# Optimization experiments

Hardware: AMD Instinct MI355X
Metric: run time of the kernel (lower is better)

## Reference

```python
"""One layer of a hybrid decoder trunk with parallel gated token mixers (Griffin-style merge).

Inputs:  x   (BATCH, SEQ, D_MODEL) float32 residual stream
         mem (BATCH, MEM_LEN, D_MODEL) float32 memory tokens
         plus per-layer parameters (leading DEPTH axis) and a final norm gain.
Output:  (BATCH, SEQ, D_MODEL)

Per layer:
  u = RMSNorm(h)
  z = u @ W_in  (single combined projection, columns partitioned among all branches)
  branch A: native sparse attention (compressed / selected top-k gathered / sliding window)
  branch B: Griffin recurrent block: GeLU gate * RG-LRU(causal depthwise conv(x))
  branch C: 4-head cross attention into memory tokens
  h += W_o( sum_b sigmoid(gate_b(u)) * y_b )
  h += W_down( relu(RMSNorm(h) @ W_up)^2 )
Then a final RMSNorm.
"""
import jax, jax.numpy as jnp
from jax import lax
import numpy as np

D_MODEL = 1024
BATCH = 8
SEQ = 2048
DEPTH = 1

MEM_LEN = 256
HEAD_DIM = 64
NSA_HEADS = 16
NSA_KV_GROUPS = 4
NSA_HPG = NSA_HEADS // NSA_KV_GROUPS
CMP_LEN = 32
CMP_STRIDE = 16
CMP_HIDDEN = 256
SEL_BLOCK = 64
SEL_TOPK = 8
WINDOW = 512
Q_BLOCK = 128
ROPE_THETA = 500000.0
ROPE_DIM = HEAD_DIM // 4
RNN_WIDTH = D_MODEL
RNN_BLOCKS = 16
RNN_BLOCK_DIM = RNN_WIDTH // RNN_BLOCKS
CONV_WIDTH = 4
RGLRU_C = 8.0
XATTN_HEADS = 4
XATTN_WIDTH = XATTN_HEADS * HEAD_DIM
D_FF = 4 * D_MODEL
N_BRANCHES = 3
RMS_EPS = 1e-6

NSA_Q = NSA_HEADS * HEAD_DIM
NSA_KV = NSA_KV_GROUPS * HEAD_DIM
NSA_GATES = NSA_HEADS * 3
IN_WIDTHS = (NSA_Q, NSA_KV, NSA_KV, NSA_KV, NSA_KV, NSA_KV, NSA_KV, NSA_GATES,
             RNN_WIDTH, RNN_WIDTH, XATTN_WIDTH, N_BRANCHES * D_MODEL)
D_IN = sum(IN_WIDTHS)


def rms_norm(x, g):
    xf = x.astype(jnp.float32)
    y = xf * lax.rsqrt(jnp.mean(xf * xf, axis=-1, keepdims=True) + RMS_EPS)
    return (y * g.astype(jnp.float32)).astype(x.dtype)


def masked_softmax(s, mask):
    s = jnp.where(mask, s.astype(jnp.float32), -jnp.inf)
    m = jnp.max(s, axis=-1, keepdims=True)
    m = jnp.where(jnp.isfinite(m), m, 0.0)
    e = jnp.exp(s - m)
    return e / jnp.maximum(jnp.sum(e, axis=-1, keepdims=True), 1e-30)


def rope_tables(pos):
    inv = 1.0 / (ROPE_THETA ** (jnp.arange(0, ROPE_DIM, 2, dtype=jnp.float32) / ROPE_DIM))
    ang = pos.astype(jnp.float32)[:, None] * inv[None, :]
    return jnp.cos(ang), jnp.sin(ang)


def apply_partial_rope(x, cos, sin):
    half = ROPE_DIM // 2
    xf = x.astype(jnp.float32)
    x1 = xf[..., :half]
    x2 = xf[..., half:ROPE_DIM]
    out = jnp.concatenate([x1 * cos - x2 * sin, x2 * cos + x1 * sin, xf[..., ROPE_DIM:]], axis=-1)
    return out.astype(x.dtype)


def cmp_to_sel_weights(n_cmp, n_sel):
    c0 = np.arange(n_cmp)[:, None] * CMP_STRIDE
    s0 = np.arange(n_sel)[None, :] * SEL_BLOCK
    ov = np.clip(np.minimum(c0 + CMP_LEN, s0 + SEL_BLOCK) - np.maximum(c0, s0), 0, None)
    return (ov / CMP_LEN).astype(np.float32)


def compress_blocks(kv, pos_emb, w1, w2):
    B, G, S, hd = kv.shape
    n_cmp = (S - CMP_LEN) // CMP_STRIDE + 1
    idx = jnp.arange(n_cmp)[:, None] * CMP_STRIDE + jnp.arange(CMP_LEN)[None, :]
    blocks = kv[:, :, idx, :] + pos_emb
    flat = blocks.reshape(B, G, n_cmp, CMP_LEN * hd)
    return jax.nn.gelu(flat @ w1) @ w2


def nsa_mixer(q, k_c, v_c, k_s, v_s, k_w, v_w, gates):
    """q (B,G,Hg,S,hd); k_c/v_c (B,G,n_cmp,hd); k_s,v_s,k_w,v_w (B,G,S,hd); gates (B,G,Hg,S,3)."""
    B, G, Hg, S, hd = q.shape
    n_cmp = k_c.shape[2]
    n_sel = S // SEL_BLOCK
    n_top = min(SEL_TOPK, n_sel)
    nq = S // Q_BLOCK
    scale = HEAD_DIM ** -0.5
    c2s = jnp.asarray(cmp_to_sel_weights(n_cmp, n_sel))
    cmp_end = jnp.arange(n_cmp) * CMP_STRIDE + (CMP_LEN - 1)
    ks_blocks = k_s.reshape(B, G, n_sel, SEL_BLOCK, hd)
    vs_blocks = v_s.reshape(B, G, n_sel, SEL_BLOCK, hd)
    kw_pad = jnp.pad(k_w, ((0, 0), (0, 0), (WINDOW, 0), (0, 0)))
    vw_pad = jnp.pad(v_w, ((0, 0), (0, 0), (WINDOW, 0), (0, 0)))
    bi = jnp.arange(B)[:, None, None, None]
    gi = jnp.arange(G)[None, :, None, None]
    blk_ids = jnp.arange(n_sel)

    def block(args):
        i, q_b, g_b = args
        t = i * Q_BLOCK + jnp.arange(Q_BLOCK)
        s_c = jnp.einsum('bghqd,bgnd->bghqn', q_b, k_c) * scale
        p_c = masked_softmax(s_c, cmp_end[None, :] <= t[:, None])
        o_c = jnp.einsum('bghqn,bgnd->bghqd', p_c.astype(q_b.dtype), v_c)
        imp = jnp.einsum('bghqn,ns->bgqs', p_c, c2s)
        cur = (t // SEL_BLOCK)[:, None]
        forced = (blk_ids == 0) | (blk_ids == cur) | (blk_ids == cur - 1)
        future = blk_ids * SEL_BLOCK > t[:, None]
        imp = jnp.where(forced, jnp.inf, jnp.where(future, -jnp.inf, imp))
        _, idx = lax.top_k(imp, n_top)
        k_g = ks_blocks[bi, gi, idx]
        v_g = vs_blocks[bi, gi, idx]
        key_pos = (idx[..., None] * SEL_BLOCK + jnp.arange(SEL_BLOCK)).reshape(B, G, 1, Q_BLOCK, n_top * SEL_BLOCK)
        s_s = jnp.einsum('bghqd,bgqkld->bghqkl', q_b, k_g).reshape(B, G, Hg, Q_BLOCK, n_top * SEL_BLOCK) * scale
        p_s = masked_softmax(s_s, key_pos <= t[:, None])
        o_s = jnp.einsum('bghqkl,bgqkld->bghqd',
                         p_s.astype(q_b.dtype).reshape(B, G, Hg, Q_BLOCK, n_top, SEL_BLOCK), v_g)
        start = i * Q_BLOCK
        k_b = lax.dynamic_slice_in_dim(kw_pad, start, Q_BLOCK + WINDOW, axis=2)
        v_b = lax.dynamic_slice_in_dim(vw_pad, start, Q_BLOCK + WINDOW, axis=2)
        w_pos = start - WINDOW + jnp.arange(Q_BLOCK + WINDOW)
        mask_w = (w_pos[None, :] <= t[:, None]) & (w_pos[None, :] > t[:, None] - WINDOW)
        s_w = jnp.einsum('bghqd,bgkd->bghqk', q_b, k_b) * scale
        p_w = masked_softmax(s_w, mask_w)
        o_w = jnp.einsum('bghqk,bgkd->bghqd', p_w.astype(q_b.dtype), v_b)
        return g_b[..., 0:1] * o_c + g_b[..., 1:2] * o_s + g_b[..., 2:3] * o_w

    q_blocks = jnp.moveaxis(q.reshape(B, G, Hg, nq, Q_BLOCK, hd), 3, 0)
    g_blocks = jnp.moveaxis(gates.reshape(B, G, Hg, nq, Q_BLOCK, 3), 3, 0)
    out = lax.map(block, (jnp.arange(nq), q_blocks, g_blocks))
    out = jnp.moveaxis(out, 0, 3).reshape(B, G, Hg, S, hd)
    return out.transpose(0, 3, 1, 2, 4).reshape(B, S, G * Hg * hd)


def causal_depthwise_conv(x, w, b):
    S = x.shape[1]
    xp = jnp.pad(x, ((0, 0), (CONV_WIDTH - 1, 0), (0, 0)))
    y = b
    for k in range(CONV_WIDTH):
        y = y + xp[:, k:k + S, :] * w[k]
    return y


def rg_lru(xr, w_a, b_a, w_i, b_i, lam):
    B, S, C = xr.shape
    xb = xr.reshape(B, S, RNN_BLOCKS, RNN_BLOCK_DIM)
    r = jax.nn.sigmoid(jnp.einsum('bsnk,nkj->bsnj', xb, w_a).reshape(B, S, C) + b_a)
    gi = jax.nn.sigmoid(jnp.einsum('bsnk,nkj->bsnj', xb, w_i).reshape(B, S, C) + b_i)
    log_a = -RGLRU_C * r.astype(jnp.float32) * jax.nn.softplus(-lam.astype(jnp.float32))
    a = jnp.exp(log_a)
    mult = jnp.sqrt(-jnp.expm1(2.0 * log_a))
    u = mult * (gi * xr).astype(jnp.float32)

    def combine(c1, c2):
        a1, b1 = c1
        a2, b2 = c2
        return a1 * a2, a2 * b1 + b2

    _, h = lax.associative_scan(combine, (a, u), axis=1)
    return h.astype(xr.dtype)


def cross_attention(q_x, mem, g_mem, w_mem_kv, w_xo):
    B, S, _ = q_x.shape
    M = mem.shape[1]
    q = q_x.reshape(B, S, XATTN_HEADS, HEAD_DIM)
    kv = (rms_norm(mem, g_mem) @ w_mem_kv).reshape(B, M, 2, XATTN_HEADS, HEAD_DIM)
    s = jnp.einsum('bshd,bmhd->bhsm', q, kv[:, :, 0]) * (HEAD_DIM ** -0.5)
    p = jax.nn.softmax(s.astype(jnp.float32), axis=-1).astype(q.dtype)
    o = jnp.einsum('bhsm,bmhd->bshd', p, kv[:, :, 1]).reshape(B, S, XATTN_WIDTH)
    return o @ w_xo


def setup_inputs(seed: int = 0) -> dict:
    key = jax.random.key(seed)
    ks = jax.random.split(key, 32)
    L = DEPTH

    def nrm(k, shape, fan_in):
        return jax.random.normal(k, shape, jnp.float32) * (fan_in ** -0.5)

    def gain(k, shape):
        return 1.0 + 0.02 * jax.random.normal(k, shape, jnp.float32)

    def small(k, shape):
        return 0.02 * jax.random.normal(k, shape, jnp.float32)

    u = jax.random.uniform(ks[20], (L, RNN_WIDTH), jnp.float32, 0.9, 0.999) ** (1.0 / RGLRU_C)
    rg_lambda = jnp.log(u) - jnp.log1p(-u)
    return {
        "x": jax.random.normal(ks[0], (BATCH, SEQ, D_MODEL), jnp.float32),
        "mem": jax.random.normal(ks[1], (BATCH, MEM_LEN, D_MODEL), jnp.float32),
        "g_mix": gain(ks[2], (L, D_MODEL)),
        "w_in": nrm(ks[3], (L, D_MODEL, D_IN), D_MODEL),
        "cmp_pos_k": small(ks[4], (L, CMP_LEN, HEAD_DIM)),
        "cmp_pos_v": small(ks[5], (L, CMP_LEN, HEAD_DIM)),
        "w_cmp_k1": nrm(ks[6], (L, CMP_LEN * HEAD_DIM, CMP_HIDDEN), CMP_LEN * HEAD_DIM),
        "w_cmp_k2": nrm(ks[7], (L, CMP_HIDDEN, HEAD_DIM), CMP_HIDDEN),
        "w_cmp_v1": nrm(ks[8], (L, CMP_LEN * HEAD_DIM, CMP_HIDDEN), CMP_LEN * HEAD_DIM),
        "w_cmp_v2": nrm(ks[9], (L, CMP_HIDDEN, HEAD_DIM), CMP_HIDDEN),
        "conv_w": nrm(ks[10], (L, CONV_WIDTH, RNN_WIDTH), CONV_WIDTH),
        "conv_b": small(ks[11], (L, RNN_WIDTH)),
        "w_rg_a": nrm(ks[12], (L, RNN_BLOCKS, RNN_BLOCK_DIM, RNN_BLOCK_DIM), RNN_BLOCK_DIM),
        "b_rg_a": small(ks[13], (L, RNN_WIDTH)),
        "w_rg_i": nrm(ks[14], (L, RNN_BLOCKS, RNN_BLOCK_DIM, RNN_BLOCK_DIM), RNN_BLOCK_DIM),
        "b_rg_i": small(ks[15], (L, RNN_WIDTH)),
        "rg_lambda": rg_lambda,
        "g_mem": gain(ks[16], (L, D_MODEL)),
        "w_mem_kv": nrm(ks[17], (L, D_MODEL, 2 * XATTN_WIDTH), D_MODEL),
        "w_xo": nrm(ks[18], (L, XATTN_WIDTH, D_MODEL), XATTN_WIDTH),
        "w_o": nrm(ks[19], (L, D_MODEL, D_MODEL), D_MODEL),
        "g_mlp": gain(ks[21], (L, D_MODEL)),
        "w_up": nrm(ks[22], (L, D_MODEL, D_FF), D_MODEL),
        "w_down": nrm(ks[23], (L, D_FF, D_MODEL), D_FF),
        "g_final": gain(ks[24], (D_MODEL,)),
    }


def reference(x, mem, g_mix, w_in, cmp_pos_k, cmp_pos_v, w_cmp_k1, w_cmp_k2, w_cmp_v1, w_cmp_v2,
              conv_w, conv_b, w_rg_a, b_rg_a, w_rg_i, b_rg_i, rg_lambda, g_mem, w_mem_kv, w_xo,
              w_o, g_mlp, w_up, w_down, g_final):
    B, S, D = x.shape
    G, Hg, hd = NSA_KV_GROUPS, NSA_HPG, HEAD_DIM
    offsets = np.cumsum(IN_WIDTHS)[:-1].tolist()
    cos, sin = rope_tables(jnp.arange(S))
    n_cmp = (S - CMP_LEN) // CMP_STRIDE + 1
    cos_c, sin_c = rope_tables(jnp.arange(n_cmp) * CMP_STRIDE + (CMP_LEN - 1))

    def to_groups(t):
        return t.reshape(B, S, G, hd).transpose(0, 2, 1, 3)

    h = x
    for l in range(DEPTH):
        u = rms_norm(h, g_mix[l])
        z = u @ w_in[l]
        (q_n, kc_raw, vc_raw, k_s, v_s, k_w, v_w, nsa_g,
         x_rnn, g_rnn, q_x, merge_g) = jnp.split(z, offsets, axis=-1)

        q = q_n.reshape(B, S, G, Hg, hd).transpose(0, 2, 3, 1, 4)
        q = apply_partial_rope(q, cos, sin)
        k_s = apply_partial_rope(to_groups(k_s), cos, sin)
        k_w = apply_partial_rope(to_groups(k_w), cos, sin)
        k_c = compress_blocks(to_groups(kc_raw), cmp_pos_k[l], w_cmp_k1[l], w_cmp_k2[l])
        k_c = apply_partial_rope(k_c, cos_c, sin_c)
        v_c = compress_blocks(to_groups(vc_raw), cmp_pos_v[l], w_cmp_v1[l], w_cmp_v2[l])
        nsa_gates = jax.nn.sigmoid(nsa_g).reshape(B, S, G, Hg, 3).transpose(0, 2, 3, 1, 4)
        y_nsa = nsa_mixer(q, k_c, v_c, k_s, to_groups(v_s), k_w, to_groups(v_w), nsa_gates)

        xc = causal_depthwise_conv(x_rnn, conv_w[l], conv_b[l])
        hr = rg_lru(xc, w_rg_a[l], b_rg_a[l], w_rg_i[l], b_rg_i[l], rg_lambda[l])
        y_rnn = jax.nn.gelu(g_rnn) * hr

        y_x = cross_attention(q_x, mem, g_mem[l], w_mem_kv[l], w_xo[l])

        gm = jax.nn.sigmoid(merge_g).reshape(B, S, N_BRANCHES, D)
        y = gm[:, :, 0] * y_nsa + gm[:, :, 1] * y_rnn + gm[:, :, 2] * y_x
        h = h + y @ w_o[l]

        v = rms_norm(h, g_mlp[l])
        h = h + jnp.square(jax.nn.relu(v @ w_up[l])) @ w_down[l]

    return rms_norm(h, g_final)
```

## Files before the change

kernel.hip:

```cpp
#include <hip/hip_runtime.h>
#include <hip/hip_cooperative_groups.h>
#include <cstdint>
#include <cstdio>
namespace cg = cooperative_groups;

#ifndef MULTI
#define MULTI 0
#endif

typedef unsigned short bf16_t;
typedef short bf16x8 __attribute__((ext_vector_type(8)));
typedef float f32x4 __attribute__((ext_vector_type(4)));
typedef __bf16 bfv2 __attribute__((ext_vector_type(2)));
typedef float f32x2 __attribute__((ext_vector_type(2)));
typedef unsigned u32x4 __attribute__((ext_vector_type(4)));
typedef unsigned u32x2 __attribute__((ext_vector_type(2)));
#define DEV __device__ __forceinline__
DEV int opaque_tid() { int t = threadIdx.x; asm volatile("" : "+v"(t)); return t; }
#define MFMA16(a, b, c) __builtin_amdgcn_mfma_f32_16x16x32_bf16((a), (b), (c), 0, 0, 0)

constexpr int T = 16384, S = 2048;
constexpr int ZW = 4480;
constexpr int C_Q = 0, C_KC = 1024, C_VC = 1280, C_KS = 1536, C_KW = 1792, C_XR = 2048, C_GR = 3072, C_QX = 4096, C_G = 4352;
constexpr int NCMP = 127;
constexpr int NCROWS = 4064;

constexpr size_t O_WTA = 0;
constexpr size_t O_WTB = O_WTA + (size_t)4992 * 1024 * 2;
constexpr size_t O_WTUP = O_WTB + (size_t)3072 * 1024 * 2;
constexpr size_t O_WTDN = O_WTUP + (size_t)4096 * 1024 * 2;
constexpr size_t O_WTO = O_WTDN + (size_t)4096 * 1024 * 2;
constexpr size_t O_WTXO = O_WTO + (size_t)1024 * 1024 * 2;
constexpr size_t O_WTMKV = O_WTXO + (size_t)1024 * 256 * 2;
constexpr size_t O_WTCK1 = O_WTMKV + (size_t)512 * 1024 * 2;
constexpr size_t O_WTCV1 = O_WTCK1 + (size_t)256 * 2048 * 2;
constexpr size_t O_WAT = O_WTCV1 + (size_t)256 * 2048 * 2;
constexpr size_t O_WIT = O_WAT + (size_t)16 * 64 * 64 * 2;
constexpr size_t O_ROPEC = O_WIT + (size_t)16 * 64 * 64 * 2;
constexpr size_t O_ROPES = O_ROPEC + (size_t)2048 * 8 * 4;
constexpr size_t O_MEMN = O_ROPES + (size_t)2048 * 8 * 4;
constexpr size_t O_MEMK = O_MEMN + (size_t)2048 * 1024 * 2;
constexpr size_t O_MEMVT = O_MEMK + (size_t)2048 * 256 * 2;
constexpr size_t O_HIDK = O_MEMVT + (size_t)2048 * 256 * 2;
constexpr size_t O_HIDV = O_HIDK + (size_t)4096 * 256 * 2;
constexpr size_t O_KC = O_HIDV + (size_t)4096 * 256 * 2;
constexpr size_t O_VCT = O_KC + (size_t)32 * 128 * 64 * 2;
constexpr size_t O_AUX_END = O_VCT + (size_t)32 * 64 * 128 * 2;
static_assert(O_AUX_END <= (size_t)64 << 20, "aux overflow");
constexpr size_t MiB = (size_t)1 << 20;
constexpr size_t W_U = 0, W_ZA = 32 * MiB, W_VST = 172 * MiB, W_VWT = 180 * MiB, W_YX = 188 * MiB, W_Y = 220 * MiB;
constexpr size_t W_H = 32 * MiB, W_VN = 0, W_HID = 96 * MiB;

struct Params {
    const float *x, *mem, *g_mix, *w_in, *cpk, *cpv, *wk1, *wk2, *wv1, *wv2, *conv_w, *conv_b, *w_a, *b_a, *w_i, *b_i, *lam,
        *g_mem, *w_mkv, *w_xo, *w_o, *g_mlp, *w_up, *w_down, *g_final;
    float* out;
    char* ws;
};

DEV float bf2f(bf16_t h) { return __uint_as_float(((unsigned)h) << 16); }
DEV unsigned pk2(float lo, float hi) { f32x2 v = {lo, hi}; bfv2 b = __builtin_convertvector(v, bfv2); return __builtin_bit_cast(unsigned, b); }
DEV bf16_t f2bf(float f) { return (bf16_t)(pk2(f, 0.f) & 0xffffu); }
DEV float lo_f(unsigned u) { return __uint_as_float(u << 16); }
DEV float hi_f(unsigned u) { return __uint_as_float(u & 0xffff0000u); }
DEV float sigm(float x) { return __builtin_amdgcn_rcpf(1.f + __expf(-x)); }
DEV float gelu_t(float x) {
    float y = 0.7978845608028654f * (x + 0.044715f * x * x * x);
    float e = __expf(2.f * y);
    float th = 1.f - 2.f * __builtin_amdgcn_rcpf(1.f + e);
    return 0.5f * x * (1.f + th);
}
DEV float wave_sum(float v) {
#pragma unroll
    for (int o = 32; o >= 1; o >>= 1) v += __shfl_xor(v, o);
    return v;
}

DEV int map_col(int mapid, int r) {
    if (mapid == 0) return r;
    if (mapid == 1) {
        if (r < 1536) return r;
        if (r < 1792) return 1536 + (r - 1536);
        if (r < 2048) return 2048 + (r - 1792);
        if (r < 3072) return 2608 + (r - 2048);
        if (r < 4096) return 3632 + (r - 3072);
        if (r < 4352) return 4656 + (r - 4096);
        if (r < 4400) return 2560 + (r - 4352);
        if (r < 4480) return -1;
        if (r < 4736) return 1792 + (r - 4480);
        return 2304 + (r - 4736);
    }
    int pn = r / 96, rem = r - pn * 96, wc = rem / 48, rem2 = rem - wc * 48, gidx = rem2 >> 4, cc = rem2 & 15;
    return 4912 + gidx * 1024 + pn * 32 + wc * 16 + cc;
}

DEV void transpose_tile(const float* __restrict__ src, int ld, bf16_t* __restrict__ dst, int K, int r0, int k0, int mapid, char* smem, int nblk = 0) {
    float* sm = (float*)smem;
    const int tid = threadIdx.x, lane = tid & 63, w = tid >> 6;
    __syncthreads();
    const int sc = map_col(mapid, r0 + lane);
#pragma unroll
    for (int i = 0; i < 16; ++i) {
        int kk = w + 4 * i;
        float v = sc >= 0 ? src[(size_t)(k0 + kk) * ld + sc] : 0.f;
        sm[kk * 65 + lane] = v;
    }
    __syncthreads();
    const int rr = tid >> 2, kq = (tid & 3) * 16;
    unsigned o[8];
#pragma unroll
    for (int e = 0; e < 8; ++e) o[e] = pk2(sm[(kq + 2 * e) * 65 + rr], sm[(kq + 2 * e + 1) * 65 + rr]);
    uint4* dp = nblk ? (uint4*)(dst + (size_t)(k0 >> 6) * nblk * 64 + (size_t)(r0 + rr) * 64 + kq) : (uint4*)(dst + (size_t)(r0 + rr) * K + k0 + kq);
    dp[0] = make_uint4(o[0], o[1], o[2], o[3]);
    dp[1] = make_uint4(o[4], o[5], o[6], o[7]);
}

template <bool OUTF32>
DEV void rownorm(const float* __restrict__ src, const float* __restrict__ g, bf16_t* dstb, float* dstf, int row, bool blk = false) {
    const int lane = threadIdx.x & 63;
    const float4* sp = (const float4*)(src + (size_t)row * 1024);
    float4 v[4];
    float ss = 0.f;
#pragma unroll
    for (int i = 0; i < 4; ++i) { v[i] = sp[lane + 64 * i]; ss += v[i].x * v[i].x + v[i].y * v[i].y + v[i].z * v[i].z + v[i].w * v[i].w; }
    ss = wave_sum(ss);
    const float r = rsqrtf(ss * (1.0f / 1024.0f) + 1e-6f);
#pragma unroll
    for (int i = 0; i < 4; ++i) {
        float4 gg = ((const float4*)g)[lane + 64 * i];
        float a = v[i].x * r * gg.x, b = v[i].y * r * gg.y, c = v[i].z * r * gg.z, d = v[i].w * r * gg.w;
        if (OUTF32) ((float4*)(dstf + (size_t)row * 1024))[lane + 64 * i] = make_float4(a, b, c, d);
        else if (blk) { const int col = 4 * (lane + 64 * i); *(uint2*)(dstb + (size_t)(col >> 6) * ((size_t)16384 * 64) + (size_t)row * 64 + (col & 63)) = make_uint2(pk2(a, b), pk2(c, d)); }
        else ((uint2*)(dstb + (size_t)row * 1024))[lane + 64 * i] = make_uint2(pk2(a, b), pk2(c, d));
    }
}

DEV void rope_job(float* ct, float* st, int job) {
    const int e = job * 256 + threadIdx.x;
    const int pos = e >> 3, i = e & 7;
    const double inv = exp(-(double)i * 0.125 * 13.122363377404328);
    const double ang = (double)pos * inv;
    const double kq = rint(ang * 0.6366197723675814);
    const double r = ang - kq * 1.5707963267948966;
    const double r2 = r * r;
    const double sn = r * (1.0 + r2 * (-1.0 / 6 + r2 * (1.0 / 120 + r2 * (-1.0 / 5040 + r2 * (1.0 / 362880 + r2 * (-1.0 / 39916800 + r2 * (1.0 / 6227020800.0)))))));
    const double cs = 1.0 + r2 * (-0.5 + r2 * (1.0 / 24 + r2 * (-1.0 / 720 + r2 * (1.0 / 40320 + r2 * (-1.0 / 3628800 + r2 * (1.0 / 479001600.0))))));
    const int q = ((int)kq) & 3;
    double s_, c_;
    if (q == 0) { s_ = sn; c_ = cs; } else if (q == 1) { s_ = cs; c_ = -sn; } else if (q == 2) { s_ = -sn; c_ = -cs; } else { s_ = -cs; c_ = sn; }
    ct[e] = (float)c_; st[e] = (float)s_;
}

struct ALPlain {
    const bf16_t* A; int lda; int ks;
    const char* base; unsigned off0;
    DEV void init(int row0, int lrow, int lk) { base = (const char*)(A + (size_t)row0 * lda); off0 = (unsigned)(lrow * lda + lk) * 2u; }
    DEV u32x4 load(int i, int k0) const { return *(const u32x4*)(base + (off0 + (unsigned)(i * 64 * lda) + (unsigned)(k0 >> 6) * (unsigned)(ks * 2))); }
    DEV u32x4 fix(int, const u32x4& v, int) const { return v; }
};
struct ALCmp {
    const bf16_t* ZA; const float* spos; int colbase;
    unsigned roff[4]; int lk_;
    DEV void init(int row0, int lrow, int lk) {
        lk_ = lk;
#pragma unroll
        for (int i = 0; i < 4; ++i) {
            const int row = row0 + lrow + 32 * i;
            const int bg = row / NCMP, n = row - bg * NCMP, b = bg >> 2, g = bg & 3;
            roff[i] = row < NCROWS ? (unsigned)(((b * S + 16 * n) * ZW + colbase + g * 64 + lk) * 2) : 0xffffffffu;
        }
    }
    DEV u32x4 load(int i, int k0) const {
        if (roff[i] == 0xffffffffu) return (u32x4){0u, 0u, 0u, 0u};
        return *(const u32x4*)((const char*)ZA + (roff[i] + (unsigned)((k0 >> 6) * ZW * 2)));
    }
    DEV u32x4 fix(int i, const u32x4& v, int k0) const {
        if (roff[i] == 0xffffffffu) return v;
        const float4 p0 = *(const float4*)(spos + k0 + lk_), p1 = *(const float4*)(spos + k0 + lk_ + 4);
        u32x4 o;
        o.x = pk2(lo_f(v.x) + p0.x, hi_f(v.x) + p0.y); o.y = pk2(lo_f(v.y) + p0.z, hi_f(v.y) + p0.w);
        o.z = pk2(lo_f(v.z) + p1.x, hi_f(v.z) + p1.y); o.w = pk2(lo_f(v.w) + p1.z, hi_f(v.w) + p1.w);
        return o;
    }
};

template <int TM, int TN, bool SWAP, class AL, class EP>
DEV void gemm_tile(AL al, const bf16_t* __restrict__ Bt, int ldb, int bks, int K, int pm, int pn, const EP& ep, char* smem) {
    constexpr int BM = TM * 32, BN = TN * 32, NA = TM, NBB = TN;
    bf16_t* sA = (bf16_t*)smem;
    bf16_t* sB = sA + BM * 72;
    const int tid = opaque_tid(), wid = tid >> 6, lane = tid & 63, wr = wid >> 1, wc = wid & 1, fr = lane & 15, fq = lane >> 4;
    f32x4 acc[TM][TN];
#pragma unroll
    for (int m = 0; m < TM; ++m)
#pragma unroll
        for (int n = 0; n < TN; ++n) acc[m][n] = (f32x4){0.f, 0.f, 0.f, 0.f};
    const int lrow = tid >> 3, lk = (tid & 7) * 8;
    u32x4 ra[NA], rb[NBB];
    al.init(pm * BM, lrow, lk);
    const char* bbase = (const char*)(Bt + (size_t)(pn * BN) * ldb);
    const unsigned boff = (unsigned)(lrow * ldb + lk) * 2u;
#pragma unroll
    for (int i = 0; i < NA; ++i) ra[i] = al.load(i, 0);
#pragma unroll
    for (int i = 0; i < NBB; ++i) rb[i] = *(const u32x4*)(bbase + (boff + (unsigned)(i * 64 * ldb)));
    int nk = K >> 6;
    asm volatile("" : "+s"(nk));
    bf16_t* sWa = sA + lrow * 72 + lk;
    bf16_t* sWb = sB + lrow * 72 + lk;
    const bf16_t* sAr = sA + (wr * TM * 16 + fr) * 72 + fq * 8;
    const bf16_t* sBr = sB + (wc * TN * 16 + fr) * 72 + fq * 8;
#pragma unroll 1
    for (int kt = 0; kt < nk; ++kt) {
        __syncthreads();
#pragma unroll
        for (int i = 0; i < NA; ++i) *(u32x4*)(sWa + (32 * i) * 72) = al.fix(i, ra[i], kt * 64);
#pragma unroll
        for (int i = 0; i < NBB; ++i) *(u32x4*)(sWb + (32 * i) * 72) = rb[i];
        __syncthreads();
        if (kt + 1 < nk) {
            const int k0 = (kt + 1) * 64;
#pragma unroll
            for (int i = 0; i < NA; ++i) ra[i] = al.load(i, k0);
#pragma unroll
            for (int i = 0; i < NBB; ++i) rb[i] = *(const u32x4*)(bbase + (boff + (unsigned)(i * 64 * ldb) + (unsigned)(k0 >> 6) * (unsigned)(bks * 2)));
        }
        __builtin_amdgcn_sched_barrier(0);
        __builtin_amdgcn_s_setprio(1);
#pragma unroll
        for (int ks = 0; ks < 2; ++ks) {
            bf16x8 bfr[TN];
#pragma unroll
            for (int n = 0; n < TN; ++n) bfr[n] = *(const bf16x8*)(sBr + (n * 16) * 72 + ks * 32);
#pragma unroll
            for (int m = 0; m < TM; ++m) {
                const bf16x8 af = *(const bf16x8*)(sAr + (m * 16) * 72 + ks * 32);
#pragma unroll
                for (int n = 0; n < TN; ++n) acc[m][n] = SWAP ? MFMA16(bfr[n], af, acc[m][n]) : MFMA16(af, bfr[n], acc[m][n]);
            }
        }
        __builtin_amdgcn_s_setprio(0);
    }
    ep.run(acc, pm * BM + wr * TM * 16, pn * BN + wc * TN * 16, fr, fq);
}

DEV uint2 pk4(const f32x4& a) { return make_uint2(pk2(a[0], a[1]), pk2(a[2], a[3])); }

template <bool SWAP>
struct EpiZA {
    bf16_t *ZA, *VST, *VWT; const float *ropec, *ropes;
    DEV void run(f32x4 (&acc)[8][4], int R0, int C0, int fr, int fq) const {
#pragma unroll
        for (int n = 0; n < 4; ++n) {
            const int col0 = C0 + n * 16;
#pragma unroll
            for (int m = 0; m < 8; ++m) {
                f32x4 a = acc[m][n];
                if (!SWAP) {
                    const int r = R0 + m * 16 + 4 * fq;
                    int c = col0 - 4480 + fr;
                    bf16_t* dst = (c < 256) ? VST : VWT;
                    c &= 255;
                    const int g = c >> 6, d = c & 63, b = r >> 11, t = r & 2047;
                    *(uint2*)(dst + ((size_t)((b * 4 + g) * 64 + d)) * S + t) = pk4(a);
                } else {
                    const int row = R0 + m * 16 + fr;
                    const bool rope = (col0 < 1024 || (col0 >= 1536 && col0 < 2048)) && ((col0 & 63) == 0);
                    if (rope) {
                        const int t = row & 2047, i0 = 4 * (fq & 1);
                        const float4 cs = *(const float4*)(ropec + t * 8 + i0), sn = *(const float4*)(ropes + t * 8 + i0);
                        const float c4[4] = {cs.x, cs.y, cs.z, cs.w}, s4[4] = {sn.x, sn.y, sn.z, sn.w};
#pragma unroll
                        for (int j = 0; j < 4; ++j) {
                            const float pr = __shfl_xor(a[j], 32);
                            a[j] = (fq & 2) ? (a[j] * c4[j] + pr * s4[j]) : (a[j] * c4[j] - pr * s4[j]);
                        }
                    }
                    if (col0 >= C_G) {
#pragma unroll
                        for (int j = 0; j < 4; ++j) a[j] = sigm(a[j]);
                    }
                    *(uint2*)(ZA + (size_t)row * ZW + col0 + 4 * fq) = pk4(a);
                }
            }
        }
    }
};
template <bool SWAP>
struct EpiMemKV {
    bf16_t *MK, *MVT;
    DEV void run(f32x4 (&acc)[8][4], int R0, int C0, int fr, int fq) const {
#pragma unroll
        for (int n = 0; n < 4; ++n)
#pragma unroll
            for (int m = 0; m < 8; ++m) {
                if (SWAP) {
                    const int c = C0 + n * 16 + 4 * fq, r = R0 + m * 16 + fr;
                    const int h = (c >> 6) & 3, d = c & 63, b = r >> 8, mm = r & 255;
                    *(uint2*)(MK + ((size_t)(b * 4 + h) * 256 + mm) * 64 + d) = pk4(acc[m][n]);
                } else {
                    const int c = C0 + n * 16 + fr, r = R0 + m * 16 + 4 * fq;
                    const int h = (c >> 6) & 3, d = c & 63, b = r >> 8, mm = r & 255;
                    *(uint2*)(MVT + ((size_t)(b * 4 + h) * 64 + d) * 256 + mm) = pk4(acc[m][n]);
                }
            }
    }
};
struct EpiHid {
    bf16_t* H;
    DEV void run(f32x4 (&acc)[4][4], int R0, int C0, int fr, int fq) const {
#pragma unroll
        for (int n = 0; n < 4; ++n)
#pragma unroll
            for (int m = 0; m < 4; ++m) {
                const int c = C0 + n * 16 + 4 * fq, r = R0 + m * 16 + fr;
                f32x4 a = acc[m][n];
#pragma unroll
                for (int j = 0; j < 4; ++j) a[j] = gelu_t(a[j]);
                if (r < NCROWS) *(uint2*)(H + (size_t)r * 256 + c) = pk4(a);
            }
    }
};
template <int ACT>
struct EpiBf {
    bf16_t* O; int ldo;
    DEV void run(f32x4 (&acc)[8][4], int R0, int C0, int fr, int fq) const {
#pragma unroll
        for (int n = 0; n < 4; ++n)
#pragma unroll
            for (int m = 0; m < 8; ++m) {
                const int c = C0 + n * 16 + 4 * fq, r = R0 + m * 16 + fr;
                f32x4 a = acc[m][n];
                if (ACT == 1) {
#pragma unroll
                    for (int j = 0; j < 4; ++j) { const float v = fmaxf(a[j], 0.f); a[j] = v * v; }
                }
                if (ACT == 1) *(uint2*)(O + (size_t)(c >> 6) * ((size_t)16384 * 64) + (size_t)r * 64 + (c & 63)) = pk4(a);
                else *(uint2*)(O + (size_t)r * ldo + c) = pk4(a);
            }
    }
};
struct EpiRes {
    const float* R; float* O;
    DEV void run(f32x4 (&acc)[8][4], int R0, int C0, int fr, int fq) const {
#pragma unroll
        for (int n = 0; n < 4; ++n)
#pragma unroll
            for (int m = 0; m < 8; ++m) {
                const size_t o = (size_t)(R0 + m * 16 + fr) * 1024 + C0 + n * 16 + 4 * fq;
                const f32x4 r = *(const f32x4*)(R + o);
                *(f32x4*)(O + o) = r + acc[m][n];
            }
    }
};
struct EpiMerge {
    const bf16_t *ZA, *YX; bf16_t* Y;
    DEV void run(f32x4 (&acc)[8][3], int R0, int C0, int fr, int fq) const {
        const int ch = (C0 / 48) * 16 + 4 * fq;
#pragma unroll
        for (int m = 0; m < 8; ++m) {
            const size_t row = (size_t)(R0 + m * 16 + fr);
            const uint2 a = *(const uint2*)(ZA + row * ZW + C_Q + ch), b = *(const uint2*)(ZA + row * ZW + C_GR + ch), c = *(const uint2*)(YX + row * 1024 + ch);
            f32x4 y;
            y[0] = sigm(acc[m][0][0]) * lo_f(a.x) + sigm(acc[m][1][0]) * lo_f(b.x) + sigm(acc[m][2][0]) * lo_f(c.x);
            y[1] = sigm(acc[m][0][1]) * hi_f(a.x) + sigm(acc[m][1][1]) * hi_f(b.x) + sigm(acc[m][2][1]) * hi_f(c.x);
            y[2] = sigm(acc[m][0][2]) * lo_f(a.y) + sigm(acc[m][1][2]) * lo_f(b.y) + sigm(acc[m][2][2]) * lo_f(c.y);
            y[3] = sigm(acc[m][0][3]) * hi_f(a.y) + sigm(acc[m][1][3]) * hi_f(b.y) + sigm(acc[m][2][3]) * hi_f(c.y);
            *(uint2*)(Y + (size_t)(ch >> 6) * ((size_t)16384 * 64) + row * 64 + (ch & 63)) = pk4(y);
        }
    }
};

DEV bool tile_map(int idx, int NT, int& pm, int& pn) {
    const int x = idx & 7, pl = (idx >> 3) & 7, pmid = (idx >> 6) & 7, st = idx >> 9;
    pm = pmid * 8 + x;
    pn = st * 8 + pl;
    return pn < NT;
}
DEV int tile_count(int NT) { return ((NT + 7) / 8) * 512; }

DEV void cmp2_job(const Params& P, int job) {
    char* aux = (char*)P.out;
    const int lane = threadIdx.x & 63, w = threadIdx.x >> 6;
    const int wj = job * 4 + w;
    const int which = wj >= NCROWS ? 1 : 0;
    const int r = wj - which * NCROWS;
    const int bg = r / NCMP, n = r - bg * NCMP;
    const bf16_t* hid = (const bf16_t*)(aux + (which ? O_HIDV : O_HIDK)) + (size_t)r * 256;
    const float* w2 = which ? P.wv2 : P.wk2;
    float acc = 0.f;
#pragma unroll 8
    for (int k = 0; k < 256; ++k) acc += bf2f(hid[k]) * w2[k * 64 + lane];
    if (!which) {
        const int pos = 16 * n + 31, i = lane & 7;
        const float cs = ((const float*)(aux + O_ROPEC))[pos * 8 + i], sn = ((const float*)(aux + O_ROPES))[pos * 8 + i];
        const float pr = __shfl_xor(acc, 8);
        float o = acc;
        if (lane < 16) o = (lane & 8) ? (acc * cs + pr * sn) : (acc * cs - pr * sn);
        bf16_t* KC = (bf16_t*)(aux + O_KC);
        KC[((size_t)bg * 128 + n) * 64 + lane] = f2bf(o);
        if (n == NCMP - 1) KC[((size_t)bg * 128 + 127) * 64 + lane] = 0;
    } else {
        bf16_t* VCT = (bf16_t*)(aux + O_VCT);
        VCT[((size_t)bg * 64 + lane) * 128 + n] = f2bf(acc);
        if (n == NCMP - 1) VCT[((size_t)bg * 64 + lane) * 128 + 127] = 0;
    }
}

DEV void rnn_job(const Params& P, int job, char* smem, bool dry) {
    char* aux = (char*)P.out;
    bf16_t* ZA = (bf16_t*)(P.ws + W_ZA);
    const int b = job >> 6, n = (job >> 2) & 15, ct = job & 3;
    bf16_t* sX = (bf16_t*)smem;
    float* sXf = (float*)(smem + 9216);
    float* sCw = (float*)(smem + 9216 + 16640);
    float* sSum = (float*)(smem + 9216 + 16640 + 1280);
    bf16_t* sRaw = (bf16_t*)(smem + 9216 + 16640 + 1280 + 2048);
    const int tid = opaque_tid(), w = tid >> 6, lane = tid & 63, fr = lane & 15, fq = lane >> 4;
    const bf16_t* WAT = (const bf16_t*)(aux + O_WAT) + n * 4096;
    const bf16_t* WIT = (const bf16_t*)(aux + O_WIT) + n * 4096;
    bf16x8 wa[2], wi[2];
#pragma unroll
    for (int ks = 0; ks < 2; ++ks) {
        wa[ks] = *(const bf16x8*)(WAT + (16 * ct + fr) * 64 + 32 * ks + 8 * fq);
        wi[ks] = *(const bf16x8*)(WIT + (16 * ct + fr) * 64 + 32 * ks + 8 * fq);
    }
    const int c = n * 64 + 16 * ct + fr;
    const float ba = P.b_a[c], bi = P.b_i[c], cl = -8.0f * log1pf(__expf(-P.lam[c]));
    float carry = 0.f;
    __syncthreads();
    for (int i = tid; i < 320; i += 256) sCw[i] = (i < 256) ? P.conv_w[(i >> 6) * 1024 + n * 64 + (i & 63)] : P.conv_b[n * 64 + (i & 63)];
    const int lt = tid >> 2, cg = (tid & 3) * 16;
    const bf16_t* xbase = ZA + (size_t)(b * S) * ZW + C_XR + n * 64 + cg;
    bf16_t* sRaw2 = sRaw + 67 * 72;
    u32x4 xm0, xm1, xh0 = {0u, 0u, 0u, 0u}, xh1 = {0u, 0u, 0u, 0u};
    { const u32x4* xp = (const u32x4*)(xbase + (size_t)lt * ZW); xm0 = xp[0]; xm1 = xp[1]; }
    *(u32x4*)(sRaw + (lt + 3) * 72 + cg) = xm0; *(u32x4*)(sRaw + (lt + 3) * 72 + cg + 8) = xm1;
    if (tid < 12) { *(u32x4*)(sRaw + lt * 72 + cg) = xh0; *(u32x4*)(sRaw + lt * 72 + cg + 8) = xh1; }
    { const u32x4* xp = (const u32x4*)(xbase + (size_t)(64 + lt) * ZW); xm0 = xp[0]; xm1 = xp[1];
      if (tid < 12) { const u32x4* hp = (const u32x4*)(xbase + (size_t)(61 + lt) * ZW); xh0 = hp[0]; xh1 = hp[1]; } }
    __syncthreads();
#pragma unroll 1
    for (int chunk = 0; chunk < 32; ++chunk) {
        const int tc = chunk * 64;
        const bf16_t* rawc = (chunk & 1) ? sRaw2 : sRaw;
        bf16_t* rawn = (chunk & 1) ? sRaw : sRaw2;
        bf16_t gv[4];
#pragma unroll
        for (int j = 0; j < 4; ++j) gv[j] = ZA[(size_t)(b * S + tc + 16 * w + 4 * fq + j) * ZW + C_GR + n * 64 + 16 * ct + fr];
        {
            float xv[16];
#pragma unroll
            for (int e4 = 0; e4 < 4; ++e4) { const float4 bb = *(const float4*)(sCw + 256 + cg + 4 * e4); xv[4 * e4] = bb.x; xv[4 * e4 + 1] = bb.y; xv[4 * e4 + 2] = bb.z; xv[4 * e4 + 3] = bb.w; }
#pragma unroll
            for (int k = 0; k < 4; ++k) {
                const u32x4 v0 = *(const u32x4*)(rawc + (lt + k) * 72 + cg), v1 = *(const u32x4*)(rawc + (lt + k) * 72 + cg + 8);
                const unsigned u[8] = {v0.x, v0.y, v0.z, v0.w, v1.x, v1.y, v1.z, v1.w};
#pragma unroll
                for (int e4 = 0; e4 < 4; ++e4) {
                    const float4 wv = *(const float4*)(sCw + k * 64 + cg + 4 * e4);
                    xv[4 * e4] += wv.x * lo_f(u[2 * e4]);
                    xv[4 * e4 + 1] += wv.y * hi_f(u[2 * e4]);
                    xv[4 * e4 + 2] += wv.z * lo_f(u[2 * e4 + 1]);
                    xv[4 * e4 + 3] += wv.w * hi_f(u[2 * e4 + 1]);
                }
            }
            if ((tid & 3) == ct) {
#pragma unroll
                for (int e = 0; e < 16; ++e) sXf[lt * 17 + e] = xv[e];
            }
            u32x4 o0 = {pk2(xv[0], xv[1]), pk2(xv[2], xv[3]), pk2(xv[4], xv[5]), pk2(xv[6], xv[7])};
            u32x4 o1 = {pk2(xv[8], xv[9]), pk2(xv[10], xv[11]), pk2(xv[12], xv[13]), pk2(xv[14], xv[15])};
            *(u32x4*)(sX + lt * 72 + cg) = o0;
            *(u32x4*)(sX + lt * 72 + cg + 8) = o1;
        }
        __syncthreads();
        f32x4 R = (f32x4){0.f, 0.f, 0.f, 0.f}, I = (f32x4){0.f, 0.f, 0.f, 0.f};
#pragma unroll
        for (int ks = 0; ks < 2; ++ks) {
            const bf16x8 af = *(const bf16x8*)(sX + (16 * w + fr) * 72 + 32 * ks + 8 * fq);
            R = MFMA16(af, wa[ks], R); I = MFMA16(af, wi[ks], I);
        }
        if (chunk + 1 < 32) {
            *(u32x4*)(rawn + (lt + 3) * 72 + cg) = xm0; *(u32x4*)(rawn + (lt + 3) * 72 + cg + 8) = xm1;
            if (tid < 12) { *(u32x4*)(rawn + lt * 72 + cg) = xh0; *(u32x4*)(rawn + lt * 72 + cg + 8) = xh1; }
        }
        float hl[4], pc[4];
        float h = 0.f, pcum = 1.f;
#pragma unroll
        for (int j = 0; j < 4; ++j) {
            const float xcv = sXf[(16 * w + 4 * fq + j) * 17 + fr];
            const float rg = sigm(R[j] + ba), gi = sigm(I[j] + bi);
            const float la = rg * cl;
            const float a_ = __expf(la);
            const float mult = sqrtf(fmaxf(1.f - a_ * a_, 0.f));
            const float u = mult * gi * xcv;
            h = a_ * h + u; pcum *= a_;
            hl[j] = h; pc[j] = pcum;
        }
        float A = pcum, H = h;
        float A1 = __shfl_up(A, 16), H1 = __shfl_up(H, 16);
        if (fq >= 1) { H = A * H1 + H; A = A * A1; }
        float A2 = __shfl_up(A, 32), H2 = __shfl_up(H, 32);
        if (fq >= 2) { H = A * H2 + H; A = A * A2; }
        float Ax = __shfl_up(A, 16), Hx = __shfl_up(H, 16);
        const float Ae = fq == 0 ? 1.f : Ax, He = fq == 0 ? 0.f : Hx;
        if (fq == 3) { sSum[w * 16 + fr] = A; sSum[64 + w * 16 + fr] = H; }
        __syncthreads();
        if (chunk + 2 < 32) {
            const u32x4* xp = (const u32x4*)(xbase + (size_t)(tc + 128 + lt) * ZW); xm0 = xp[0]; xm1 = xp[1];
            if (tid < 12) { const u32x4* hp = (const u32x4*)(xbase + (size_t)(tc + 125 + lt) * ZW); xh0 = hp[0]; xh1 = hp[1]; }
        }
        float cin = carry, mycin = 0.f;
#pragma unroll
        for (int ww = 0; ww < 4; ++ww) {
            if (ww == w) mycin = cin;
            cin = sSum[ww * 16 + fr] * cin + sSum[64 + ww * 16 + fr];
        }
        carry = cin;
        const float sq = Ae * mycin + He;
#pragma unroll
        for (int j = 0; j < 4; ++j) {
            const float hfin = hl[j] + pc[j] * sq;
            const size_t grow = (size_t)(b * S + tc + 16 * w + 4 * fq + j);
            bf16_t* op = dry ? ((bf16_t*)(P.ws + W_YX) + grow * 1024 + n * 64 + 16 * ct + fr) : (ZA + grow * ZW + C_GR + n * 64 + 16 * ct + fr);
            *op = f2bf(gelu_t(bf2f(gv[j])) * hfin);
        }
    }
}

constexpr float EXPC = 0.125f * 1.4426950408889634f;
struct AttnAcc { f32x4 o[4][2]; float m[2], l[2]; };
DEV void attn_init(AttnAcc& a) {
#pragma unroll
    for (int d = 0; d < 4; ++d)
#pragma unroll
        for (int q = 0; q < 2; ++q) a.o[d][q] = (f32x4){0.f, 0.f, 0.f, 0.f};
    a.m[0] = a.m[1] = -INFINITY; a.l[0] = a.l[1] = 0.f;
}
DEV bf16x8 mk8(unsigned a, unsigned b, unsigned c, unsigned d) { u32x4 u = {a, b, c, d}; return __builtin_bit_cast(bf16x8, u); }

template <class MF>
DEV void attn_step(const bf16_t* sK, const bf16_t* sVt, int vstride, const bf16x8 (&qf)[2][2], AttnAcc& st, const MF& mf, int fr, int fq) {
    f32x4 s[4][2];
#pragma unroll
    for (int kt = 0; kt < 4; ++kt) {
        s[kt][0] = (f32x4){0.f, 0.f, 0.f, 0.f}; s[kt][1] = (f32x4){0.f, 0.f, 0.f, 0.f};
#pragma unroll
        for (int ks = 0; ks < 2; ++ks) {
            const bf16x8 kf = *(const bf16x8*)(sK + (16 * kt + fr) * 72 + 32 * ks + 8 * fq);
            s[kt][0] = MFMA16(kf, qf[0][ks], s[kt][0]);
            s[kt][1] = MFMA16(kf, qf[1][ks], s[kt][1]);
        }
    }
#pragma unroll
    for (int qt = 0; qt < 2; ++qt) {
        float mx = -INFINITY;
#pragma unroll
        for (int kt = 0; kt < 4; ++kt)
#pragma unroll
            for (int j = 0; j < 4; ++j) {
                const float v = mf(qt, 16 * kt + 4 * fq + j) ? s[kt][qt][j] : -INFINITY;
                s[kt][qt][j] = v; mx = fmaxf(mx, v);
            }
        mx = fmaxf(mx, __shfl_xor(mx, 16)); mx = fmaxf(mx, __shfl_xor(mx, 32));
        const float mn = fmaxf(st.m[qt], mx);
        float alpha = 1.f, msub = 0.f;
        if (mn != -INFINITY) { alpha = __builtin_amdgcn_exp2f((st.m[qt] - mn) * EXPC); msub = mn; }
        st.m[qt] = mn;
        float ps = 0.f;
#pragma unroll
        for (int kt = 0; kt < 4; ++kt)
#pragma unroll
            for (int j = 0; j < 4; ++j) { const float p = __builtin_amdgcn_exp2f((s[kt][qt][j] - msub) * EXPC); s[kt][qt][j] = p; ps += p; }
        st.l[qt] = st.l[qt] * alpha + ps;
#pragma unroll
        for (int dt = 0; dt < 4; ++dt) st.o[dt][qt] *= alpha;
    }
#pragma unroll
    for (int ks = 0; ks < 2; ++ks) {
        bf16x8 pf[2];
#pragma unroll
        for (int qt = 0; qt < 2; ++qt)
            pf[qt] = mk8(pk2(s[2 * ks][qt][0], s[2 * ks][qt][1]), pk2(s[2 * ks][qt][2], s[2 * ks][qt][3]),
                         pk2(s[2 * ks + 1][qt][0], s[2 * ks + 1][qt][1]), pk2(s[2 * ks + 1][qt][2], s[2 * ks + 1][qt][3]));
#pragma unroll
        for (int dt = 0; dt < 4; ++dt) {
            const u32x2 v0 = *(const u32x2*)(sVt + (16 * dt + fr) * vstride + 32 * ks + 4 * fq);
            const u32x2 v1 = *(const u32x2*)(sVt + (16 * dt + fr) * vstride + 32 * ks + 16 + 4 * fq);
            const bf16x8 vf = mk8(v0.x, v0.y, v1.x, v1.y);
            st.o[dt][0] = MFMA16(vf, pf[0], st.o[dt][0]);
            st.o[dt][1] = MFMA16(vf, pf[1], st.o[dt][1]);
        }
    }
}
DEV void attn_step_fast(const bf16_t* sK, const bf16_t* sVt, const bf16x8 (&qf)[2][2], AttnAcc& st, const float (&bitoff)[2], int fr, int fq) {
    f32x4 s[4][2];
#pragma unroll
    for (int kt = 0; kt < 4; ++kt) {
        s[kt][0] = (f32x4){0.f, 0.f, 0.f, 0.f}; s[kt][1] = (f32x4){0.f, 0.f, 0.f, 0.f};
#pragma unroll
        for (int ks = 0; ks < 2; ++ks) {
            const bf16x8 kf = *(const bf16x8*)(sK + (16 * kt + fr) * 72 + 32 * ks + 8 * fq);
            s[kt][0] = MFMA16(kf, qf[0][ks], s[kt][0]);
            s[kt][1] = MFMA16(kf, qf[1][ks], s[kt][1]);
        }
    }
#pragma unroll
    for (int qt = 0; qt < 2; ++qt) {
        float mx = fmaxf(fmaxf(s[0][qt][0], s[0][qt][1]), fmaxf(s[0][qt][2], s[0][qt][3]));
#pragma unroll
        for (int kt = 1; kt < 4; ++kt) mx = fmaxf(mx, fmaxf(fmaxf(s[kt][qt][0], s[kt][qt][1]), fmaxf(s[kt][qt][2], s[kt][qt][3])));
        mx = fmaxf(mx, __shfl_xor(mx, 16)); mx = fmaxf(mx, __shfl_xor(mx, 32));
        const float mn = fmaxf(st.m[qt], mx);
        const float alpha = __builtin_amdgcn_exp2f((st.m[qt] - mn) * EXPC);
        st.m[qt] = mn;
        const float off = bitoff[qt] - mn * EXPC;
        float ps = 0.f;
#pragma unroll
        for (int kt = 0; kt < 4; ++kt)
#pragma unroll
            for (int j = 0; j < 4; ++j) { const float p = __builtin_amdgcn_exp2f(fmaf(s[kt][qt][j], EXPC, off)); s[kt][qt][j] = p; ps += p; }
        st.l[qt] = st.l[qt] * alpha + ps;
#pragma unroll
        for (int dt = 0; dt < 4; ++dt) st.o[dt][qt] *= alpha;
    }
#pragma unroll
    for (int ks = 0; ks < 2; ++ks) {
        bf16x8 pf[2];
#pragma unroll
        for (int qt = 0; qt < 2; ++qt)
            pf[qt] = mk8(pk2(s[2 * ks][qt][0], s[2 * ks][qt][1]), pk2(s[2 * ks][qt][2], s[2 * ks][qt][3]),
                         pk2(s[2 * ks + 1][qt][0], s[2 * ks + 1][qt][1]), pk2(s[2 * ks + 1][qt][2], s[2 * ks + 1][qt][3]));
#pragma unroll
        for (int dt = 0; dt < 4; ++dt) {
            const u32x2 v0 = *(const u32x2*)(sVt + (16 * dt + fr) * 72 + 32 * ks + 4 * fq);
            const u32x2 v1 = *(const u32x2*)(sVt + (16 * dt + fr) * 72 + 32 * ks + 16 + 4 * fq);
            const bf16x8 vf = mk8(v0.x, v0.y, v1.x, v1.y);
            st.o[dt][0] = MFMA16(vf, pf[0], st.o[dt][0]);
            st.o[dt][1] = MFMA16(vf, pf[1], st.o[dt][1]);
        }
    }
}
DEV void attn_fold_out(bf16_t* const (&op)[2], const AttnAcc& st, const float (&gate)[2]) {
#pragma unroll
    for (int qt = 0; qt < 2; ++qt) {
        float l = st.l[qt];
        l += __shfl_xor(l, 16); l += __shfl_xor(l, 32);
        const float sc = gate[qt] * __builtin_amdgcn_rcpf(fmaxf(l, 1e-30f));
#pragma unroll
        for (int dt = 0; dt < 4; ++dt) {
            const uint2 pv = *(const uint2*)(op[qt] + 16 * dt);
            f32x4 r = st.o[dt][qt] * sc;
            r[0] += lo_f(pv.x); r[1] += hi_f(pv.x); r[2] += lo_f(pv.y); r[3] += hi_f(pv.y);
            *(uint2*)(op[qt] + 16 * dt) = make_uint2(pk2(r[0], r[1]), pk2(r[2], r[3]));
        }
    }
}
DEV void attn_fold(f32x4 (&tot)[4][2], const AttnAcc& st, const float (&gate)[2]) {
#pragma unroll
    for (int qt = 0; qt < 2; ++qt) {
        float l = st.l[qt];
        l += __shfl_xor(l, 16); l += __shfl_xor(l, 32);
        const float sc = gate[qt] * __builtin_amdgcn_rcpf(fmaxf(l, 1e-30f));
#pragma unroll
        for (int dt = 0; dt < 4; ++dt) tot[dt][qt] += st.o[dt][qt] * sc;
    }
}
DEV void ld64(u32x4 (&r)[2], const bf16_t* src, size_t sstride, int tid) {
#pragma unroll
    for (int i = 0; i < 2; ++i) { const int c = tid + 256 * i; r[i] = *(const u32x4*)(src + (size_t)(c >> 3) * sstride + (c & 7) * 8); }
}
DEV void st64(bf16_t* dst, const u32x4 (&r)[2], int tid) {
#pragma unroll
    for (int i = 0; i < 2; ++i) { const int c = tid + 256 * i; *(u32x4*)(dst + (c >> 3) * 72 + (c & 7) * 8) = r[i]; }
}

#define OUTP(QT) ((dry ? (bf16_t*)(P.ws + W_YX) + (size_t)(b * S + tq[QT]) * 1024 : ZA + (size_t)(b * S + tq[QT]) * ZW + C_Q) + head * 64 + 4 * fq)
#define LOAD_GATE(G2, BR) float G2[2]; { G2[0] = bf2f(ZA[(size_t)(b * S + tq[0]) * ZW + C_G + head * 3 + (BR)]); G2[1] = bf2f(ZA[(size_t)(b * S + tq[1]) * ZW + C_G + head * 3 + (BR)]); }
struct MaskAll { DEV bool operator()(int, int) const { return true; } };
struct MaskSel { unsigned bit[2]; int t[2]; int k0; DEV bool operator()(int qt, int kk) const { return bit[qt] && (k0 + kk <= t[qt]); } };
struct MaskWin { int t[2]; int k0; DEV bool operator()(int qt, int kk) const { const int k = k0 + kk; return k <= t[qt] && k > t[qt] - 512; } };

DEV void xattn_job(const Params& P, int job, char* smem, bool dry) {
    char* aux = (char*)P.out;
    bf16_t* ZA = (bf16_t*)(P.ws + W_ZA);
    const int qb = job & 15, h = (job >> 4) & 3, b = job >> 6;
    bf16_t* sK = (bf16_t*)smem;
    bf16_t* sVt = sK + 64 * 72;
    const int tid = opaque_tid(), w = tid >> 6, lane = tid & 63, fr = lane & 15, fq = lane >> 4;
    const int t0 = qb * 128 + w * 32;
    bf16x8 qf[2][2];
#pragma unroll
    for (int qt = 0; qt < 2; ++qt)
#pragma unroll
        for (int ks = 0; ks < 2; ++ks) qf[qt][ks] = *(const bf16x8*)(ZA + (size_t)(b * S + t0 + 16 * qt + fr) * ZW + C_QX + h * 64 + 32 * ks + 8 * fq);
    const bf16_t* MK = (const bf16_t*)(aux + O_MEMK) + (size_t)(b * 4 + h) * 256 * 64;
    const bf16_t* MVT = (const bf16_t*)(aux + O_MEMVT) + (size_t)(b * 4 + h) * 64 * 256;
    AttnAcc st; attn_init(st);
    u32x4 rk[2], rv[2];
    ld64(rk, MK, 64, tid); ld64(rv, MVT, 256, tid);
#pragma unroll 1
    for (int jb = 0; jb < 4; ++jb) {
        __syncthreads();
        st64(sK, rk, tid); st64(sVt, rv, tid);
        __syncthreads();
        if (jb + 1 < 4) { ld64(rk, MK + (size_t)(jb + 1) * 64 * 64, 64, tid); ld64(rv, MVT + (jb + 1) * 64, 256, tid); }
        __builtin_amdgcn_sched_barrier(0);
        { const float z2[2] = {0.f, 0.f}; attn_step_fast(sK, sVt, qf, st, z2, fr, fq); }
    }
    f32x4 tot[4][2];
#pragma unroll
    for (int dt = 0; dt < 4; ++dt) { tot[dt][0] = (f32x4){0.f, 0.f, 0.f, 0.f}; tot[dt][1] = (f32x4){0.f, 0.f, 0.f, 0.f}; }
    const float one[2] = {1.f, 1.f};
    attn_fold(tot, st, one);
#pragma unroll
    for (int qt = 0; qt < 2; ++qt)
#pragma unroll
        for (int dt = 0; dt < 4; ++dt)
            *(uint2*)((dry ? (bf16_t*)(P.ws + W_Y) + (size_t)(b * S + t0 + 16 * qt + fr) * 1024 : ZA + (size_t)(b * S + t0 + 16 * qt + fr) * ZW + C_QX) + h * 64 + 16 * dt + 4 * fq) =
                make_uint2(pk2(tot[dt][qt][0], tot[dt][qt][1]), pk2(tot[dt][qt][2], tot[dt][qt][3]));
}

DEV void nsa_job(const Params& P, int job, char* smem, bool dry) {
    char* aux = (char*)P.out;
    bf16_t* ZA = (bf16_t*)(P.ws + W_ZA);
    const int bg = job & 31, qb = 63 - (job >> 5), b = bg >> 2, g = bg & 3, t0 = qb * 32;
    bf16_t* sK = (bf16_t*)smem;
    bf16_t* sVt = (bf16_t*)(smem + 18432);
    float* sImp = (float*)(smem + 18432 + 17408);
    unsigned* sSel = (unsigned*)(smem + 18432 + 17408 + 16384);
    const int tid = opaque_tid(), w = tid >> 6, lane = tid & 63, fr = lane & 15, fq = lane >> 4;
    const int head = g * 4 + w;
    int tq[2];
    bf16x8 qf[2][2];
#pragma unroll
    for (int qt = 0; qt < 2; ++qt) {
        tq[qt] = t0 + 16 * qt + fr;
        const bf16_t* rowp = ZA + (size_t)(b * S + tq[qt]) * ZW;
#pragma unroll
        for (int ks = 0; ks < 2; ++ks) qf[qt][ks] = *(const bf16x8*)(rowp + C_Q + head * 64 + 32 * ks + 8 * fq);
    }
    f32x4 tot[4][2];
#pragma unroll
    for (int dt = 0; dt < 4; ++dt) { tot[dt][0] = (f32x4){0.f, 0.f, 0.f, 0.f}; tot[dt][1] = (f32x4){0.f, 0.f, 0.f, 0.f}; }

    {
        const bf16_t* KC = (const bf16_t*)(aux + O_KC) + (size_t)bg * 128 * 64;
        const bf16_t* VCT = (const bf16_t*)(aux + O_VCT) + (size_t)bg * 64 * 128;
        __syncthreads();
#pragma unroll
        for (int i = 0; i < 4; ++i) {
            const int c = tid + 256 * i;
            { const int r = c >> 3, k = (c & 7) * 8; *(u32x4*)(sK + r * 72 + k) = *(const u32x4*)(KC + r * 64 + k); }
            { const int r = c >> 4, k = (c & 15) * 8; *(u32x4*)(sVt + r * 136 + k) = *(const u32x4*)(VCT + r * 128 + k); }
        }
        __syncthreads();
#pragma unroll
        for (int qt = 0; qt < 2; ++qt) {
            const float g0 = bf2f(ZA[(size_t)(b * S + tq[qt]) * ZW + C_G + head * 3 + 0]);
            f32x4 s[8];
#pragma unroll
            for (int kt = 0; kt < 8; ++kt) {
                s[kt] = (f32x4){0.f, 0.f, 0.f, 0.f};
#pragma unroll
                for (int ks = 0; ks < 2; ++ks) {
                    const bf16x8 kf = *(const bf16x8*)(sK + (16 * kt + fr) * 72 + 32 * ks + 8 * fq);
                    s[kt] = MFMA16(kf, qf[qt][ks], s[kt]);
                }
            }
            float mx = -INFINITY;
#pragma unroll
            for (int kt = 0; kt < 8; ++kt)
#pragma unroll
                for (int j = 0; j < 4; ++j) {
                    const int n = 16 * kt + 4 * fq + j;
                    const float v = (n < NCMP && 16 * n + 31 <= tq[qt]) ? s[kt][j] : -INFINITY;
                    s[kt][j] = v; mx = fmaxf(mx, v);
                }
            mx = fmaxf(mx, __shfl_xor(mx, 16)); mx = fmaxf(mx, __shfl_xor(mx, 32));
            const float msub = (mx == -INFINITY) ? 0.f : mx;
            float ps = 0.f;
#pragma unroll
            for (int kt = 0; kt < 8; ++kt)
#pragma unroll
                for (int j = 0; j < 4; ++j) { const float p = __builtin_amdgcn_exp2f((s[kt][j] - msub) * EXPC); s[kt][j] = p; ps += p; }
            ps += __shfl_xor(ps, 16); ps += __shfl_xor(ps, 32);
            const float inv = __builtin_amdgcn_rcpf(fmaxf(ps, 1e-30f));
            float bprev = 0.f;
#pragma unroll
            for (int kt = 0; kt < 8; ++kt) {
                s[kt] *= inv;
                const float a = s[kt][0] + s[kt][1] + s[kt][2] + 0.5f * s[kt][3];
                const float bq = 0.5f * s[kt][3];
                const float x = __shfl(bq, (lane + 48) & 63);
                const float y = __shfl(bprev, (lane + 48) & 63);
                sImp[(w * 32 + 16 * qt + fr) * 32 + 4 * kt + fq] = a + (fq > 0 ? x : y);
                bprev = bq;
            }
#pragma unroll
            for (int ks = 0; ks < 4; ++ks) {
                const f32x4 pa = s[2 * ks] * g0, pb = s[2 * ks + 1] * g0;
                const bf16x8 pf = mk8(pk2(pa[0], pa[1]), pk2(pa[2], pa[3]), pk2(pb[0], pb[1]), pk2(pb[2], pb[3]));
#pragma unroll
                for (int dt = 0; dt < 4; ++dt) {
                    const u32x2 v0 = *(const u32x2*)(sVt + (16 * dt + fr) * 136 + 32 * ks + 4 * fq);
                    const u32x2 v1 = *(const u32x2*)(sVt + (16 * dt + fr) * 136 + 32 * ks + 16 + 4 * fq);
                    tot[dt][qt] = MFMA16(mk8(v0.x, v0.y, v1.x, v1.y), pf, tot[dt][qt]);
                }
            }
            __builtin_amdgcn_sched_barrier(0);
        }
    }
#pragma unroll
    for (int qt = 0; qt < 2; ++qt) {
        bf16_t* op = (dry ? (bf16_t*)(P.ws + W_YX) + (size_t)(b * S + tq[qt]) * 1024 : ZA + (size_t)(b * S + tq[qt]) * ZW + C_Q) + head * 64 + 4 * fq;
#pragma unroll
        for (int dt = 0; dt < 4; ++dt) *(uint2*)(op + 16 * dt) = pk4(tot[dt][qt]);
    }
    __syncthreads();
    {
        float myv[4];
#pragma unroll
        for (int i = 0; i < 4; ++i) {
            const int pidx = tid + 256 * i, q = pidx >> 5, m = pidx & 31;
            const int t = t0 + q, cur = t >> 6;
            const float sum = ((sImp[(0 * 32 + q) * 32 + m] + sImp[(1 * 32 + q) * 32 + m]) + sImp[(2 * 32 + q) * 32 + m]) + sImp[(3 * 32 + q) * 32 + m];
            const bool forced = (m == 0) || (m == cur) || (m == cur - 1);
            const bool future = m * 64 > t;
            myv[i] = forced ? INFINITY : (future ? -INFINITY : sum);
        }
        if (tid == 0) sSel[32] = 0u;
        __syncthreads();
#pragma unroll
        for (int i = 0; i < 4; ++i) { const int pidx = tid + 256 * i; sImp[pidx] = myv[i]; }
        __syncthreads();
        unsigned wun = 0u;
#pragma unroll
        for (int i = 0; i < 4; ++i) {
            const int pidx = tid + 256 * i, q = pidx >> 5, m = pidx & 31;
            const float v = myv[i];
            int rank = 0;
#pragma unroll
            for (int m2 = 0; m2 < 32; ++m2) {
                const float o = sImp[q * 32 + m2];
                rank += (o > v || (o == v && m2 < m)) ? 1 : 0;
            }
            const bool selb = (rank < 8) && (v > -INFINITY);
            const unsigned long long bal = __ballot(selb);
            const unsigned mk = (unsigned)(bal >> (32 * (lane >> 5)));
            if ((lane & 31) == 0) sSel[q] = mk;
            wun |= (unsigned)bal | (unsigned)(bal >> 32);
        }
        if (lane == 0) atomicOr(&sSel[32], wun);
    }
    __syncthreads();
    const unsigned uni = sSel[32];
    const int jmax = (t0 + 31) >> 6;
    {
        AttnAcc st; attn_init(st);
        const bf16_t* Kb = ZA + (size_t)(b * S) * ZW + C_KS + g * 64;
        const bf16_t* Vb = (const bf16_t*)(P.ws + W_VST) + (size_t)bg * 64 * S;
        unsigned rem = uni & ((2u << jmax) - 1u);
        u32x4 rk[2], rv[2];
        if (rem) { const int j0 = __builtin_ctz(rem); ld64(rk, Kb + (size_t)(j0 * 64) * ZW, ZW, tid); ld64(rv, Vb + j0 * 64, S, tid); }
#pragma unroll 1
        while (rem) {
            const int jb = __builtin_ctz(rem);
            rem &= rem - 1u;
            __syncthreads();
            st64(sK, rk, tid); st64(sVt, rv, tid);
            __syncthreads();
            if (rem) { const int jn = __builtin_ctz(rem); ld64(rk, Kb + (size_t)(jn * 64) * ZW, ZW, tid); ld64(rv, Vb + jn * 64, S, tid); }
            __builtin_amdgcn_sched_barrier(0);
            if (jb * 64 + 63 <= t0) {
                const float bo[2] = {((sSel[fr] >> jb) & 1u) ? 0.f : -INFINITY, ((sSel[16 + fr] >> jb) & 1u) ? 0.f : -INFINITY};
                attn_step_fast(sK, sVt, qf, st, bo, fr, fq);
            } else {
                MaskSel mf; mf.bit[0] = (sSel[fr] >> jb) & 1u; mf.bit[1] = (sSel[16 + fr] >> jb) & 1u; mf.t[0] = tq[0]; mf.t[1] = tq[1]; mf.k0 = jb * 64;
                attn_step(sK, sVt, 72, qf, st, mf, fr, fq);
            }
        }
        { LOAD_GATE(g1, 1) bf16_t* const op2[2] = {OUTP(0), OUTP(1)}; attn_fold_out(op2, st, g1); }
    }
    {
        AttnAcc st; attn_init(st);
        const bf16_t* Kb = ZA + (size_t)(b * S) * ZW + C_KW + g * 64;
        const bf16_t* Vb = (const bf16_t*)(P.ws + W_VWT) + (size_t)bg * 64 * S;
#pragma unroll
        for (int qt = 0; qt < 2; ++qt) {
            const int npad = 511 - tq[qt];
            if (npad > 0) { st.m[qt] = 0.f; st.l[qt] = (fq == 0) ? (float)npad : 0.f; }
        }
        int jlo = t0 - 511; jlo = jlo < 0 ? 0 : (jlo >> 6);
        u32x4 rk[2], rv[2];
        ld64(rk, Kb + (size_t)(jlo * 64) * ZW, ZW, tid); ld64(rv, Vb + jlo * 64, S, tid);
#pragma unroll 1
        for (int jb = jlo; jb <= jmax; ++jb) {
            __syncthreads();
            st64(sK, rk, tid); st64(sVt, rv, tid);
            __syncthreads();
            if (jb < jmax) { ld64(rk, Kb + (size_t)((jb + 1) * 64) * ZW, ZW, tid); ld64(rv, Vb + (jb + 1) * 64, S, tid); }
            __builtin_amdgcn_sched_barrier(0);
            if (jb * 64 + 63 <= t0 && jb * 64 > t0 + 31 - 512) {
                const float z2[2] = {0.f, 0.f};
                attn_step_fast(sK, sVt, qf, st, z2, fr, fq);
            } else {
                MaskWin mf; mf.t[0] = tq[0]; mf.t[1] = tq[1]; mf.k0 = jb * 64;
                attn_step(sK, sVt, 72, qf, st, mf, fr, fq);
            }
        }
        { LOAD_GATE(g2, 2) bf16_t* const op2[2] = {OUTP(0), OUTP(1)}; attn_fold_out(op2, st, g2); }
    }
}


#define XB_TMO      128
#define XB_XCNT(j)  (256  + 64 * (j))
#define XB_XSUB(j)  (1280 + 64 * (j))
#define XB_XGEN(j)  (2304 + 64 * (j))
#define XB_TOP      3328
#define XB_TOPGEN   3392
#define XCD_BAR_WORDS 3456
#define XB_SPIN_CAP (1u << 18)
#define LAS __attribute__((address_space(3)))
DEV unsigned xb_ld(unsigned* p) { return __hip_atomic_load(p, __ATOMIC_RELAXED, __HIP_MEMORY_SCOPE_AGENT); }
DEV unsigned xb_add(unsigned* p, unsigned v) { return __hip_atomic_fetch_add(p, v, __ATOMIC_RELAXED, __HIP_MEMORY_SCOPE_AGENT); }
DEV unsigned xb_xcc_id() { return (unsigned)__builtin_amdgcn_s_getreg((3 << 11) | 20) & 0xFu; }
#define XB_SPIN(cond, bar) do { unsigned _sp = 0; while (cond) { __builtin_amdgcn_s_sleep(1); \
    if ((++_sp & 255u) == 0u) { if (xb_ld(&(bar)[XB_TMO])) break; if (_sp > XB_SPIN_CAP) { atomicAdd(&(bar)[XB_TMO], 1u); break; } } } } while (0)
struct XcdBarrier { unsigned* bar; unsigned x; volatile LAS unsigned* st; };
DEV XcdBarrier xcd_barrier_post(unsigned* bar, volatile LAS unsigned* st) {
    XcdBarrier b; b.bar = bar; b.x = xb_xcc_id(); b.st = st;
    if (threadIdx.x == 0) (void)xb_add(&bar[XB_XCNT(b.x)], 1u);
    return b;
}
DEV void xcd_barrier_complete(unsigned* bar, unsigned x, unsigned& nloc, unsigned& nx) {
    const unsigned G = gridDim.x * gridDim.y * gridDim.z;
    unsigned sum, cnt, mine, sp = 0u;
    for (;;) {
        sum = 0u; cnt = 0u; mine = 0u;
#pragma unroll
        for (unsigned j = 0; j < 16; ++j) { const unsigned c = xb_ld(&bar[XB_XCNT(j)]); sum += c; cnt += (c > 0u) ? 1u : 0u; mine = (j == x) ? c : mine; }
        if (sum == G) break;
        __builtin_amdgcn_s_sleep(1);
        if ((++sp & 255u) == 0u) { if (xb_ld(&bar[XB_TMO])) break; if (sp > XB_SPIN_CAP) { atomicAdd(&bar[XB_TMO], 1u); break; } }
    }
    nloc = mine > 0u ? mine : 1u; nx = cnt > 0u ? cnt : 1u;
}
DEV void xcd_barrier(const XcdBarrier& b) {
    asm volatile("s_waitcnt vmcnt(0)" ::: "memory");
    __syncthreads();
    if (threadIdx.x == 0) {
        unsigned* bar = b.bar;
        __builtin_amdgcn_s_waitcnt(0);
        unsigned nloc = b.st[0], nx = b.st[1];
        if (nloc == 0u) { xcd_barrier_complete(bar, b.x, nloc, nx); b.st[0] = nloc; b.st[1] = nx; }
        const unsigned old = xb_add(&bar[XB_XSUB(b.x)], 1u);
        const unsigned gen = old / nloc;
        if (old + 1u == (gen + 1u) * nloc) {
            __builtin_amdgcn_fence(__ATOMIC_RELEASE, "agent");
            asm volatile("s_waitcnt vmcnt(0)" ::: "memory");
            const unsigned og = xb_add(&bar[XB_TOP], 1u);
            const unsigned tg = og / nx;
            if (og + 1u == (tg + 1u) * nx) xb_add(&bar[XB_TOPGEN], 1u);
            else XB_SPIN(xb_ld(&bar[XB_TOPGEN]) == tg, bar);
            __builtin_amdgcn_fence(__ATOMIC_ACQUIRE, "agent");
            xb_add(&bar[XB_XGEN(b.x)], 1u);
            asm volatile("s_waitcnt vmcnt(0)" ::: "memory");
        } else {
            XB_SPIN(xb_ld(&bar[XB_XGEN(b.x)]) == gen, bar);
            __builtin_amdgcn_fence(__ATOMIC_ACQUIRE, "agent");
            asm volatile("s_waitcnt vmcnt(0)" ::: "memory");
        }
    }
    __syncthreads();
}
constexpr size_t W_BAR = 252 * MiB;

constexpr int NPHASE = 11;
constexpr int SMEM_BYTES = 55296;

template <int PH, bool DRY = false>
DEV void run_phase(const Params& P, char* smem) {
    const int nb = gridDim.x, bid = blockIdx.x;
    char* aux = (char*)P.out;
    char* ws = P.ws;
    bf16_t* ZA = (bf16_t*)(ws + W_ZA);
    if (PH == 0) {
        for (int job = bid; job < 4800 + 4096 + 512 + 64; job += nb) {
            int j = job;
            if (j < 4800) {
                bool done = false;
#define TR(SRC, LD, DSTOFF, KK, NN, MAP, BLK)                                                                                  \
    if (!done) { const int nrt = (NN) / 64, nt = nrt * ((KK) / 64);                                                              \
        if (j < nt) { transpose_tile((SRC), (LD), (bf16_t*)(aux + (DSTOFF)), (KK), (j % nrt) * 64, (j / nrt) * 64, (MAP), smem, (BLK) ? (NN) : 0); done = true; } else j -= nt; }
                TR(P.w_in, 7984, O_WTA, 1024, 4992, 1, 1)
                TR(P.w_in, 7984, O_WTB, 1024, 3072, 2, 1)
                TR(P.w_up, 4096, O_WTUP, 1024, 4096, 0, 1)
                TR(P.w_down, 1024, O_WTDN, 4096, 1024, 0, 1)
                TR(P.w_o, 1024, O_WTO, 1024, 1024, 0, 1)
                TR(P.w_xo, 1024, O_WTXO, 256, 1024, 0, 0)
                TR(P.w_mkv, 512, O_WTMKV, 1024, 512, 0, 0)
                TR(P.wk1, 256, O_WTCK1, 2048, 256, 0, 0)
                TR(P.wv1, 256, O_WTCV1, 2048, 256, 0, 0)
#undef TR
                if (!done) {
                    if (j < 16) transpose_tile(P.w_a + j * 4096, 64, (bf16_t*)(aux + O_WAT) + j * 4096, 64, 0, 0, 0, smem);
                    else { j -= 16; transpose_tile(P.w_i + j * 4096, 64, (bf16_t*)(aux + O_WIT) + j * 4096, 64, 0, 0, 0, smem); }
                }
                continue;
            }
            j -= 4800;
            if (j < 4096) { rownorm<false>(P.x, P.g_mix, (bf16_t*)(ws + W_U), nullptr, j * 4 + (threadIdx.x >> 6), true); continue; }
            j -= 4096;
            if (j < 512) { rownorm<false>(P.mem, P.g_mem, (bf16_t*)(aux + O_MEMN), nullptr, j * 4 + (threadIdx.x >> 6)); continue; }
            j -= 512;
            rope_job((float*)(aux + O_ROPEC), (float*)(aux + O_ROPES), j);
        }
    } else if (PH == 1) {
        const int nA = tile_count(39);
        for (int job = bid; job < 32 + nA; job += nb) {
            if (job < 32) {
                ALPlain al; al.A = (const bf16_t*)(aux + O_MEMN); al.lda = 1024; al.ks = 64;
                const int pm = job & 7, pn = job >> 3;
                if (pn < 2) { EpiMemKV<true> ep{(bf16_t*)(aux + O_MEMK), (bf16_t*)(aux + O_MEMVT)}; gemm_tile<8, 4, true>(al, (const bf16_t*)(aux + O_WTMKV), 1024, 64, 1024, pm, pn, ep, smem); }
                else { EpiMemKV<false> ep{(bf16_t*)(aux + O_MEMK), (bf16_t*)(aux + O_MEMVT)}; gemm_tile<8, 4, false>(al, (const bf16_t*)(aux + O_WTMKV), 1024, 64, 1024, pm, pn, ep, smem); }
            } else {
                int pm, pn;
                if (!tile_map(job - 32, 39, pm, pn)) continue;
                ALPlain al; al.A = (const bf16_t*)(ws + W_U); al.lda = 64; al.ks = 16384 * 64;
                if (pn < 35) { EpiZA<true> ep{ZA, (bf16_t*)(ws + W_VST), (bf16_t*)(ws + W_VWT), (const float*)(aux + O_ROPEC), (const float*)(aux + O_ROPES)};
                    gemm_tile<8, 4, true>(al, (const bf16_t*)(aux + O_WTA), 64, 4992 * 64, 1024, pm, pn, ep, smem); }
                else { EpiZA<false> ep{ZA, (bf16_t*)(ws + W_VST), (bf16_t*)(ws + W_VWT), (const float*)(aux + O_ROPEC), (const float*)(aux + O_ROPES)};
                    gemm_tile<8, 4, false>(al, (const bf16_t*)(aux + O_WTA), 64, 4992 * 64, 1024, pm, pn, ep, smem); }
            }
        }
    } else if (PH == 2) {
        for (int job = bid; job < 1280; job += nb) {
            if (job < 128) {
                const int j = job, which = j >> 6, pm = (j & 63) >> 1, pn = j & 1;
                float* sPos = (float*)(smem + 36864);
                __syncthreads();
                { const float* pg = which ? P.cpv : P.cpk; const int t8 = threadIdx.x * 8; *(float4*)(sPos + t8) = *(const float4*)(pg + t8); *(float4*)(sPos + t8 + 4) = *(const float4*)(pg + t8 + 4); }
                ALCmp al; al.ZA = ZA; al.spos = sPos; al.colbase = which ? C_VC : C_KC;
                EpiHid ep{(bf16_t*)(aux + (which ? O_HIDV : O_HIDK))};
                gemm_tile<4, 4, true>(al, (const bf16_t*)(aux + (which ? O_WTCV1 : O_WTCK1)), 2048, 64, 2048, pm, pn, ep, smem);
            } else if (job < 640) rnn_job(P, job - 128, smem, DRY);
            else if (job < 1024) xattn_job(P, job - 640, smem, DRY);
            else if (job >= 1152) xattn_job(P, job - 1152 + 384, smem, DRY);
        }
    } else if (PH == 3) {
        for (int job = bid; job < 2032; job += nb) cmp2_job(P, job);
    } else if (PH == 4) {
        for (int job = bid; job < 2048 + 512; job += nb) {
            if (job < 2048) nsa_job(P, job, smem, DRY);
            else if (!DRY) {
                int pm, pn;
                if (!tile_map(job - 2048, 8, pm, pn)) continue;
                ALPlain al; al.A = ZA + C_QX; al.lda = ZW; al.ks = 64;
                EpiBf<0> ep{(bf16_t*)(ws + W_YX), 1024};
                gemm_tile<8, 4, true>(al, (const bf16_t*)(aux + O_WTXO), 256, 64, 256, pm, pn, ep, smem);
            }
        }
    } else if (PH == 5) {
        for (int job = bid; job < tile_count(32); job += nb) {
            int pm, pn;
            if (!tile_map(job, 32, pm, pn)) continue;
            ALPlain al; al.A = (const bf16_t*)(ws + W_U); al.lda = 64; al.ks = 16384 * 64;
            EpiMerge ep{ZA, (const bf16_t*)(ws + W_YX), (bf16_t*)(ws + W_Y)};
            gemm_tile<8, 3, true>(al, (const bf16_t*)(aux + O_WTB), 64, 3072 * 64, 1024, pm, pn, ep, smem);
        }
    } else if (PH == 6) {
        for (int job = bid; job < tile_count(8); job += nb) {
            int pm, pn;
            if (!tile_map(job, 8, pm, pn)) continue;
            ALPlain al; al.A = (const bf16_t*)(ws + W_Y); al.lda = 64; al.ks = 16384 * 64;
            EpiRes ep{P.x, (float*)(ws + W_H)};
            gemm_tile<8, 4, true>(al, (const bf16_t*)(aux + O_WTO), 64, 1024 * 64, 1024, pm, pn, ep, smem);
        }
    } else if (PH == 7) {
        for (int job = bid; job < 4096; job += nb) rownorm<false>((const float*)(ws + W_H), P.g_mlp, (bf16_t*)(ws + W_VN), nullptr, job * 4 + (threadIdx.x >> 6), true);
    } else if (PH == 8) {
        for (int job = bid; job < tile_count(32); job += nb) {
            int pm, pn;
            if (!tile_map(job, 32, pm, pn)) continue;
            ALPlain al; al.A = (const bf16_t*)(ws + W_VN); al.lda = 64; al.ks = 16384 * 64;
            EpiBf<1> ep{(bf16_t*)(ws + W_HID), 4096};
            gemm_tile<8, 4, true>(al, (const bf16_t*)(aux + O_WTUP), 64, 4096 * 64, 1024, pm, pn, ep, smem);
        }
    } else if (PH == 9) {
        for (int job = bid; job < tile_count(8); job += nb) {
            int pm, pn;
            if (!tile_map(job, 8, pm, pn)) continue;
            ALPlain al; al.A = (const bf16_t*)(ws + W_HID); al.lda = 64; al.ks = 16384 * 64;
            EpiRes ep{(const float*)(ws + W_H), (float*)(ws + W_H)};
            gemm_tile<8, 4, true>(al, (const bf16_t*)(aux + O_WTDN), 64, 1024 * 64, 4096, pm, pn, ep, smem);
        }
    } else if (PH == 10) {
        for (int job = bid; job < 4096; job += nb) rownorm<true>((const float*)(ws + W_H), P.g_final, nullptr, P.out, job * 4 + (threadIdx.x >> 6));
    }
}

#if MULTI
template <int PH>
__global__ void __launch_bounds__(256, 2) phase_kernel(Params P) {
    __shared__ __attribute__((aligned(16))) char smem[SMEM_BYTES];
    run_phase<PH>(P, smem);
}
#else
__global__ void __launch_bounds__(256, 2) mega_kernel(Params P) {
    __shared__ __attribute__((aligned(16))) char smem[SMEM_BYTES];
    cg::grid_group grid = cg::this_grid();
    __shared__ uint4 xb_words;
    if (threadIdx.x == 0) xb_words = make_uint4(0u, 0u, 0u, 0u);
    __syncthreads();
    XcdBarrier xb = xcd_barrier_post((unsigned*)(P.ws + W_BAR), (volatile LAS unsigned*)&xb_words);
    if (P.ws == nullptr) grid.sync();
#ifndef REP
#define REP -1
#endif
#define GSYNC() xcd_barrier(xb)
#define PHASE(k) { if (REP == k && k != 9) { run_phase<k, true>(P, smem); GSYNC(); } run_phase<k>(P, smem); GSYNC(); }
    PHASE(0) PHASE(1) PHASE(2) PHASE(3) PHASE(4) PHASE(5) PHASE(6) PHASE(7) PHASE(8) PHASE(9)
    if (REP == 10) { run_phase<10>(P, smem); GSYNC(); }
    if (REP == 11) { GSYNC(); GSYNC(); GSYNC(); GSYNC(); GSYNC(); GSYNC(); GSYNC(); GSYNC(); GSYNC(); GSYNC(); }
    run_phase<10>(P, smem);
}
#endif

extern "C" void kernel_launch(void* const* d_in, const int* in_sizes, int n_in, void* d_out, int out_size, void* d_ws, size_t ws_size,
                              hipStream_t stream) {
    Params P{};
    const float** pp = (const float**)&P;
    for (int i = 0; i < 25; ++i) pp[i] = (const float*)d_in[i];
    P.out = (float*)d_out;
    P.ws = (char*)d_ws;
#if MULTI
    const int G = 1024;
    phase_kernel<0><<<G, 256, 0, stream>>>(P);
    phase_kernel<1><<<G, 256, 0, stream>>>(P);
    phase_kernel<2><<<G, 256, 0, stream>>>(P);
    phase_kernel<3><<<G, 256, 0, stream>>>(P);
    phase_kernel<4><<<G, 256, 0, stream>>>(P);
    phase_kernel<5><<<G, 256, 0, stream>>>(P);
    phase_kernel<6><<<G, 256, 0, stream>>>(P);
    phase_kernel<7><<<G, 256, 0, stream>>>(P);
    phase_kernel<8><<<G, 256, 0, stream>>>(P);
    phase_kernel<9><<<G, 256, 0, stream>>>(P);
    phase_kernel<10><<<G, 256, 0, stream>>>(P);
#else
    static int grid_blocks = 0;
    if (!grid_blocks) {
        int dev = 0, cus = 0, per_cu = 0;
        hipGetDevice(&dev);
        hipDeviceGetAttribute(&cus, hipDeviceAttributeMultiprocessorCount, dev);
        hipOccupancyMaxActiveBlocksPerMultiprocessor(&per_cu, mega_kernel, 256, 0);
        if (per_cu > 2) per_cu = 2;
        if (per_cu < 1) per_cu = 1;
        grid_blocks = cus * per_cu;
    }
    hipMemsetAsync((char*)d_ws + W_BAR, 0, XCD_BAR_WORDS * 4, stream);
    void* args[] = {&P};
    hipError_t e = hipLaunchCooperativeKernel((void*)mega_kernel, dim3(grid_blocks), dim3(256), args, 0, stream);
    if (e != hipSuccess) fprintf(stderr, "cooperative launch failed: %s (grid %d)\n", hipGetErrorString(e), grid_blocks);
#endif
}
```

Before: 1.414 ms.

## Move megakernel to 512-thread blocks with pipelined 256x256 GEMM engine

Switches the persistent cooperative kernel from two 256-thread blocks per CU to one 512-thread block using dynamic shared memory. Large projections now run through a new 256x256-tile GEMM path that stages operands straight into LDS with global_load_lds, double-buffers them, uses swizzled LDS layouts, and orders tiles by XCD. Weight layouts and column maps are redone to match, and the non-GEMM jobs are paired into sub-halves of the bigger block. It targets GEMM throughput and fewer LDS round-trips, but gives up per-CU block parallelism and makes the code much more complex.

```diff
diff --git a/kernel.hip b/kernel.hip
--- a/kernel.hip
+++ b/kernel.hip
@@ -16,7 +16,8 @@
 typedef unsigned u32x4 __attribute__((ext_vector_type(4)));
 typedef unsigned u32x2 __attribute__((ext_vector_type(2)));
 #define DEV __device__ __forceinline__
-DEV int opaque_tid() { int t = threadIdx.x; asm volatile("" : "+v"(t)); return t; }
+DEV int opaque_tid() { int t = threadIdx.x & 255; asm volatile("" : "+v"(t)); return t; }
+DEV int opaque_tid512() { int t = threadIdx.x; asm volatile("" : "+v"(t)); return t; }
 #define MFMA16(a, b, c) __builtin_amdgcn_mfma_f32_16x16x32_bf16((a), (b), (c), 0, 0, 0)
 
 constexpr int T = 16384, S = 2048;
@@ -26,8 +27,8 @@
 constexpr int NCROWS = 4064;
 
 constexpr size_t O_WTA = 0;
-constexpr size_t O_WTB = O_WTA + (size_t)4992 * 1024 * 2;
-constexpr size_t O_WTUP = O_WTB + (size_t)3072 * 1024 * 2;
+constexpr size_t O_WTB = O_WTA + (size_t)5120 * 1024 * 2;
+constexpr size_t O_WTUP = O_WTB + (size_t)4096 * 1024 * 2;
 constexpr size_t O_WTDN = O_WTUP + (size_t)4096 * 1024 * 2;
 constexpr size_t O_WTO = O_WTDN + (size_t)4096 * 1024 * 2;
 constexpr size_t O_WTXO = O_WTO + (size_t)1024 * 1024 * 2;
@@ -85,18 +86,19 @@
         if (r < 3072) return 2608 + (r - 2048);
         if (r < 4096) return 3632 + (r - 3072);
         if (r < 4352) return 4656 + (r - 4096);
-        if (r < 4400) return 2560 + (r - 4352);
-        if (r < 4480) return -1;
-        if (r < 4736) return 1792 + (r - 4480);
-        return 2304 + (r - 4736);
-    }
-    int pn = r / 96, rem = r - pn * 96, wc = rem / 48, rem2 = rem - wc * 48, gidx = rem2 >> 4, cc = rem2 & 15;
-    return 4912 + gidx * 1024 + pn * 32 + wc * 16 + cc;
+        if (r < 4608) return 1792 + (r - 4352);
+        if (r < 4864) return 2304 + (r - 4608);
+        if (r < 4912) return 2560 + (r - 4864);
+        return -1;
+    }
+    const int pn = r >> 8, rem = r & 255, bj = rem >> 7, wc = (rem >> 5) & 3, n = (rem >> 4) & 1, c16 = rem & 15, slot = 2 * bj + n;
+    if (slot == 3) return -1;
+    return 4912 + slot * 1024 + pn * 64 + wc * 16 + c16;
 }
 
 DEV void transpose_tile(const float* __restrict__ src, int ld, bf16_t* __restrict__ dst, int K, int r0, int k0, int mapid, char* smem, int nblk = 0) {
     float* sm = (float*)smem;
-    const int tid = threadIdx.x, lane = tid & 63, w = tid >> 6;
+    const int tid = threadIdx.x & 255, lane = tid & 63, w = tid >> 6;
     __syncthreads();
     const int sc = map_col(mapid, r0 + lane);
 #pragma unroll
@@ -117,7 +119,7 @@
 
 template <bool OUTF32>
 DEV void rownorm(const float* __restrict__ src, const float* __restrict__ g, bf16_t* dstb, float* dstf, int row, bool blk = false) {
-    const int lane = threadIdx.x & 63;
+    const int lane = opaque_tid() & 63;
     const float4* sp = (const float4*)(src + (size_t)row * 1024);
     float4 v[4];
     float ss = 0.f;
@@ -136,7 +138,7 @@
 }
 
 DEV void rope_job(float* ct, float* st, int job) {
-    const int e = job * 256 + threadIdx.x;
+    const int e = job * 256 + (threadIdx.x & 255);
     const int pos = e >> 3, i = e & 7;
     const double inv = exp(-(double)i * 0.125 * 13.122363377404328);
     const double ang = (double)pos * inv;
@@ -155,7 +157,7 @@
     const bf16_t* A; int lda; int ks;
     const char* base; unsigned off0;
     DEV void init(int row0, int lrow, int lk) { base = (const char*)(A + (size_t)row0 * lda); off0 = (unsigned)(lrow * lda + lk) * 2u; }
-    DEV u32x4 load(int i, int k0) const { return *(const u32x4*)(base + (off0 + (unsigned)(i * 64 * lda) + (unsigned)(k0 >> 6) * (unsigned)(ks * 2))); }
+    DEV u32x4 load(int i, int k0) const { return *(const u32x4*)(base + (off0 + (unsigned)(i * 128 * lda) + (unsigned)(k0 >> 6) * (unsigned)(ks * 2))); }
     DEV u32x4 fix(int, const u32x4& v, int) const { return v; }
 };
 struct ALCmp {
@@ -165,7 +167,7 @@
         lk_ = lk;
 #pragma unroll
         for (int i = 0; i < 4; ++i) {
-            const int row = row0 + lrow + 32 * i;
+            const int row = row0 + lrow + 64 * i;
             const int bg = row / NCMP, n = row - bg * NCMP, b = bg >> 2, g = bg & 3;
             roff[i] = row < NCROWS ? (unsigned)(((b * S + 16 * n) * ZW + colbase + g * 64 + lk) * 2) : 0xffffffffu;
         }
@@ -186,10 +188,10 @@
 
 template <int TM, int TN, bool SWAP, class AL, class EP>
 DEV void gemm_tile(AL al, const bf16_t* __restrict__ Bt, int ldb, int bks, int K, int pm, int pn, const EP& ep, char* smem) {
-    constexpr int BM = TM * 32, BN = TN * 32, NA = TM, NBB = TN;
+    constexpr int BM = TM * 32, BN = TN * 64, NA = BM / 64, NBB = (BN + 63) / 64;
     bf16_t* sA = (bf16_t*)smem;
     bf16_t* sB = sA + BM * 72;
-    const int tid = opaque_tid(), wid = tid >> 6, lane = tid & 63, wr = wid >> 1, wc = wid & 1, fr = lane & 15, fq = lane >> 4;
+    const int tid = opaque_tid512(), wid = tid >> 6, lane = tid & 63, wr = wid >> 2, wc = wid & 3, fr = lane & 15, fq = lane >> 4;
     f32x4 acc[TM][TN];
 #pragma unroll
     for (int m = 0; m < TM; ++m)
@@ -201,9 +203,11 @@
     const char* bbase = (const char*)(Bt + (size_t)(pn * BN) * ldb);
     const unsigned boff = (unsigned)(lrow * ldb + lk) * 2u;
 #pragma unroll
+    for (int i = 0; i < NBB; ++i) rb[i] = (u32x4){0u, 0u, 0u, 0u};
+#pragma unroll
     for (int i = 0; i < NA; ++i) ra[i] = al.load(i, 0);
 #pragma unroll
-    for (int i = 0; i < NBB; ++i) rb[i] = *(const u32x4*)(bbase + (boff + (unsigned)(i * 64 * ldb)));
+    for (int i = 0; i < NBB; ++i) if (BN % 64 == 0 || lrow + 64 * i < BN) rb[i] = *(const u32x4*)(bbase + (boff + (unsigned)(i * 128 * ldb)));
     int nk = K >> 6;
     asm volatile("" : "+s"(nk));
     bf16_t* sWa = sA + lrow * 72 + lk;
@@ -214,16 +218,16 @@
     for (int kt = 0; kt < nk; ++kt) {
         __syncthreads();
 #pragma unroll
-        for (int i = 0; i < NA; ++i) *(u32x4*)(sWa + (32 * i) * 72) = al.fix(i, ra[i], kt * 64);
-#pragma unroll
-        for (int i = 0; i < NBB; ++i) *(u32x4*)(sWb + (32 * i) * 72) = rb[i];
+        for (int i = 0; i < NA; ++i) *(u32x4*)(sWa + (64 * i) * 72) = al.fix(i, ra[i], kt * 64);
+#pragma unroll
+        for (int i = 0; i < NBB; ++i) if (BN % 64 == 0 || lrow + 64 * i < BN) *(u32x4*)(sWb + (64 * i) * 72) = rb[i];
         __syncthreads();
         if (kt + 1 < nk) {
             const int k0 = (kt + 1) * 64;
 #pragma unroll
             for (int i = 0; i < NA; ++i) ra[i] = al.load(i, k0);
 #pragma unroll
-            for (int i = 0; i < NBB; ++i) rb[i] = *(const u32x4*)(bbase + (boff + (unsigned)(i * 64 * ldb) + (unsigned)(k0 >> 6) * (unsigned)(bks * 2)));
+            for (int i = 0; i < NBB; ++i) if (BN % 64 == 0 || lrow + 64 * i < BN) rb[i] = *(const u32x4*)(bbase + (boff + (unsigned)(i * 128 * ldb) + (unsigned)(k0 >> 6) * (unsigned)(bks * 2)));
         }
         __builtin_amdgcn_sched_barrier(0);
         __builtin_amdgcn_s_setprio(1);
@@ -246,84 +250,156 @@
 
 DEV uint2 pk4(const f32x4& a) { return make_uint2(pk2(a[0], a[1]), pk2(a[2], a[3])); }
 
-template <bool SWAP>
-struct EpiZA {
-    bf16_t *ZA, *VST, *VWT; const float *ropec, *ropes;
-    DEV void run(f32x4 (&acc)[8][4], int R0, int C0, int fr, int fq) const {
-#pragma unroll
-        for (int n = 0; n < 4; ++n) {
-            const int col0 = C0 + n * 16;
-#pragma unroll
-            for (int m = 0; m < 8; ++m) {
-                f32x4 a = acc[m][n];
-                if (!SWAP) {
-                    const int r = R0 + m * 16 + 4 * fq;
-                    int c = col0 - 4480 + fr;
-                    bf16_t* dst = (c < 256) ? VST : VWT;
-                    c &= 255;
-                    const int g = c >> 6, d = c & 63, b = r >> 11, t = r & 2047;
-                    *(uint2*)(dst + ((size_t)((b * 4 + g) * 64 + d)) * S + t) = pk4(a);
-                } else {
-                    const int row = R0 + m * 16 + fr;
-                    const bool rope = (col0 < 1024 || (col0 >= 1536 && col0 < 2048)) && ((col0 & 63) == 0);
-                    if (rope) {
-                        const int t = row & 2047, i0 = 4 * (fq & 1);
-                        const float4 cs = *(const float4*)(ropec + t * 8 + i0), sn = *(const float4*)(ropes + t * 8 + i0);
-                        const float c4[4] = {cs.x, cs.y, cs.z, cs.w}, s4[4] = {sn.x, sn.y, sn.z, sn.w};
-#pragma unroll
-                        for (int j = 0; j < 4; ++j) {
-                            const float pr = __shfl_xor(a[j], 32);
-                            a[j] = (fq & 2) ? (a[j] * c4[j] + pr * s4[j]) : (a[j] * c4[j] - pr * s4[j]);
-                        }
-                    }
-                    if (col0 >= C_G) {
-#pragma unroll
-                        for (int j = 0; j < 4; ++j) a[j] = sigm(a[j]);
-                    }
-                    *(uint2*)(ZA + (size_t)row * ZW + col0 + 4 * fq) = pk4(a);
-                }
-            }
-        }
-    }
+namespace pg8 {
+#define PG8_LAS __attribute__((address_space(3)))
+typedef unsigned short bf16_t;
+typedef short bf16x8 __attribute__((ext_vector_type(8)));
+typedef float f32x4 __attribute__((ext_vector_type(4)));
+typedef unsigned u32x4 __attribute__((ext_vector_type(4)));
+constexpr int BM = 256, BK = 64, HALF = 128, HTB = HALF * BK * 2  , STAGE_BYTES = 8 * HTB, NXCD = 8, WGM = 8;
+
+__host__ __device__ __forceinline__ int lds_byte(int r, int c) { const int st = (r >> 4) * 2 + (c >> 5), rr = r & 15, cc = c & 31, ob = rr * 64 + cc * 2; return st * 1024 + (ob ^ (((ob >> 9) & 1) << 5)); }
+__host__ __device__ __forceinline__ void stage_rc(int b, int& R, int& C) { const int st = b / 1024, sb = b % 1024, swz = sb ^ (((sb >> 9) & 1) << 5); R = (st >> 1) * 16 + swz / 64; C = (st & 1) * 32 + (swz % 64) / 2; }
+__host__ __device__ __forceinline__ int perm32(int rho) { const int n = rho >> 4, i = rho & 15; return 8 * (i >> 2) + 4 * n + (i & 3); }
+
+struct Unit { int pm, pn; };
+struct Gemm { const bf16_t* A; const bf16_t* Bt; int M, N, K, lda, ldb; };
+
+struct StaticOrder {
+    int nM, nN, nwg, G, c;
+    __host__ __device__ void init(int M, int N, int G_, int c_) { nM = M / BM; nN = N / BM; nwg = nM * nN; G = G_; c = c_; }
+    __host__ __device__ bool next(int i, Unit& u) const {
+        const long L = (long)i * G + c; if (L >= nwg) return false;
+        int wgid = (int)L; { const int q = nwg / NXCD, r = nwg % NXCD, xcd = wgid % NXCD, off = wgid / NXCD; wgid = (xcd < r ? xcd * (q + 1) : r * (q + 1) + (xcd - r) * q) + off; }
+        const int nig = WGM * nN, gid = wgid / nig, fm = gid * WGM, gsz = (nM - fm) < WGM ? (nM - fm) : WGM;
+        u.pm = fm + ((wgid % nig) % gsz); u.pn = (wgid % nig) / gsz; return true;
+    }
+    __device__ __forceinline__ void a_ready(const Unit&) const {}
+    __device__ __forceinline__ void done(const Unit&) const {}
 };
-template <bool SWAP>
-struct EpiMemKV {
-    bf16_t *MK, *MVT;
-    DEV void run(f32x4 (&acc)[8][4], int R0, int C0, int fr, int fq) const {
-#pragma unroll
-        for (int n = 0; n < 4; ++n)
-#pragma unroll
-            for (int m = 0; m < 8; ++m) {
-                if (SWAP) {
-                    const int c = C0 + n * 16 + 4 * fq, r = R0 + m * 16 + fr;
-                    const int h = (c >> 6) & 3, d = c & 63, b = r >> 8, mm = r & 255;
-                    *(uint2*)(MK + ((size_t)(b * 4 + h) * 256 + mm) * 64 + d) = pk4(acc[m][n]);
-                } else {
-                    const int c = C0 + n * 16 + fr, r = R0 + m * 16 + 4 * fq;
-                    const int h = (c >> 6) & 3, d = c & 63, b = r >> 8, mm = r & 255;
-                    *(uint2*)(MVT + ((size_t)(b * 4 + h) * 64 + d) * 256 + mm) = pk4(acc[m][n]);
-                }
-            }
-    }
-};
+
+template <class Epi, class Sched, bool ALIGN_EPI = false, bool SP2 = false>
+__device__ __forceinline__ void gemm_phase(PG8_LAS unsigned char* lds, const Gemm g, const Sched& S, const Epi& E) {
+    const int tid = opaque_tid512(), wid = __builtin_amdgcn_readfirstlane(tid >> 6), lane = tid & 63, wr = wid >> 2, wc = wid & 3, fr = lane & 15, fq = lane >> 4;
+    const int K = g.K, nt = K / BK;
+    unsigned voffA[2], voffB[2];
+#pragma unroll
+    for (int i = 0; i < 2; ++i) { int R, C; stage_rc(tid * 16 + i * 8192, R, C); const int Rb = Epi::PERM ? ((R & ~31) + perm32(R & 31)) : R;
+        voffA[i] = (unsigned)(R * g.lda + C) * 2u; voffB[i] = (unsigned)(Rb * g.ldb + C) * 2u; }
+    const size_t kstep = (size_t)(BK * 2);
+    const size_t hstepA = (size_t)HALF * g.lda * 2, hstepB = (size_t)HALF * g.ldb * 2;
+    const size_t tstepA = 2 * hstepA, tstepB = 2 * hstepB;
+    const unsigned ldsw = (unsigned)wid * 1024u;
+    const int aoff = lds_byte(wr * 64 + fr, fq * 8), boff = lds_byte(wc * 32 + fr, fq * 8);
+#define PG8_SA(b, h) (((b) * 2 + (h)) * HTB)
+#define PG8_SB(b, h) ((4 + (b) * 2 + (h)) * HTB)
+#define PG8_STAGE(bufoff, gbase, voff) do { _Pragma("unroll") for (int _i = 0; _i < 2; ++_i) \
+        __builtin_amdgcn_global_load_lds((const unsigned*)((const char*)(gbase) + (voff)[_i]), (PG8_LAS unsigned*)(lds + (bufoff) + ldsw + _i * 8192), 16, 0, 0); } while (0)
+#define PG8_LDA(dst, b, h) do { _Pragma("unroll") for (int m = 0; m < 4; ++m) _Pragma("unroll") for (int k = 0; k < 2; ++k) dst[m][k] = *(const PG8_LAS bf16x8*)(lds + PG8_SA(b, h) + aoff + m * 2048 + k * 1024); } while (0)
+#define PG8_LDB(dst, b, h) do { _Pragma("unroll") for (int n = 0; n < 2; ++n) _Pragma("unroll") for (int k = 0; k < 2; ++k) dst[n][k] = *(const PG8_LAS bf16x8*)(lds + PG8_SB(b, h) + boff + n * 2048 + k * 1024); } while (0)
+#define PG8_MMA(ai, bj, At, Bt) do { __builtin_amdgcn_s_setprio(1); _Pragma("unroll") for (int m = 0; m < 4; ++m) _Pragma("unroll") for (int n = 0; n < 2; ++n) _Pragma("unroll") for (int k = 0; k < 2; ++k) \
+        acc[ai][bj][m][n] = __builtin_amdgcn_mfma_f32_16x16x32_bf16(Bt[n][k], At[m][k], acc[ai][bj][m][n], 0, 0, 0); __builtin_amdgcn_s_setprio(0); } while (0)
+#define PG8_WAIT_V(n) asm volatile("s_waitcnt vmcnt(" #n ")" ::: "memory")
+#define PG8_WAIT_L(n) asm volatile("s_waitcnt lgkmcnt(" #n ")" ::: "memory")
+#define PG8_BAR __builtin_amdgcn_s_barrier()
+#define PG8_SCHED __builtin_amdgcn_sched_barrier(0)
+    Unit cur, nxt; int ui = 0;
+    if (!S.next(0, cur)) return;
+    f32x4 acc[2][2][4][2];
+#pragma unroll
+    for (int a = 0; a < 2; ++a)
+#pragma unroll
+        for (int b = 0; b < 2; ++b)
+#pragma unroll
+            for (int m = 0; m < 4; ++m)
+#pragma unroll
+                for (int n = 0; n < 2; ++n) acc[a][b][m][n] = (f32x4){0.f, 0.f, 0.f, 0.f};
+    bf16x8 At[4][2], B0[2][2], B1[2][2];
+    const char* cA = (const char*)g.A + (size_t)cur.pm * tstepA; const char* cB = (const char*)g.Bt + (size_t)cur.pn * tstepB;
+    S.a_ready(cur);
+    if constexpr (SP2) {
+        PG8_STAGE(PG8_SB(0, 0), cB, voffB); PG8_STAGE(PG8_SB(0, 1), cB + hstepB, voffB); PG8_STAGE(PG8_SA(0, 0), cA, voffA); PG8_STAGE(PG8_SA(0, 1), cA + hstepA, voffA);
+        if (wr == 1) PG8_BAR;
+        PG8_WAIT_V(2); PG8_BAR;
+        PG8_STAGE(PG8_SB(1, 0), cB + kstep, voffB); PG8_STAGE(PG8_SA(1, 0), cA + kstep, voffA); PG8_STAGE(PG8_SB(1, 1), cB + hstepB + kstep, voffB);
+        PG8_WAIT_V(6); PG8_BAR;
+    } else {
+        PG8_STAGE(PG8_SB(0, 0), cB, voffB); PG8_STAGE(PG8_SA(0, 0), cA, voffA); PG8_STAGE(PG8_SB(0, 1), cB + hstepB, voffB); PG8_STAGE(PG8_SA(0, 1), cA + hstepA, voffA);
+        if (wr == 1) PG8_BAR;
+        PG8_WAIT_V(4); PG8_BAR;
+        PG8_STAGE(PG8_SB(1, 0), cB + kstep, voffB); PG8_STAGE(PG8_SA(1, 0), cA + kstep, voffA); PG8_STAGE(PG8_SB(1, 1), cB + hstepB + kstep, voffB);
+        PG8_WAIT_V(6); PG8_BAR;
+    }
+    for (;;) {
+        const bool has_next = S.next(ui + 1, nxt);
+        const char* nA = has_next ? (const char*)g.A + (size_t)nxt.pm * tstepA : cA; const char* nB = has_next ? (const char*)g.Bt + (size_t)nxt.pn * tstepB : cB;
+        for (int t = 0; t < nt; t += 2) {
+            const bool last = (t == nt - 2);
+            const char* a1 = cA + (size_t)(t + 1) * kstep;
+            const char* a2 = last ? nA : cA + (size_t)(t + 2) * kstep; const char* b2 = last ? nB : cB + (size_t)(t + 2) * kstep;
+            const char* a3 = a2 + kstep; const char* b3 = b2 + kstep;
+            if (last && has_next) S.a_ready(nxt);
+            if constexpr (SP2) {
+            PG8_LDB(B0, 0, 0); PG8_LDB(B1, 0, 1); PG8_SCHED; PG8_LDA(At, 0, 0); PG8_STAGE(PG8_SA(1, 1), a1 + hstepA, voffA);
+            PG8_WAIT_V(8); PG8_WAIT_L(0); PG8_BAR; PG8_MMA(0, 0, At, B0); PG8_MMA(0, 1, At, B1); PG8_BAR; PG8_SCHED;
+            PG8_LDA(At, 0, 1); PG8_STAGE(PG8_SB(0, 0), b2, voffB); PG8_STAGE(PG8_SB(0, 1), b2 + hstepB, voffB); PG8_STAGE(PG8_SA(0, 0), a2, voffA);
+            PG8_WAIT_V(8); PG8_WAIT_L(0); PG8_BAR; PG8_MMA(1, 0, At, B0); PG8_MMA(1, 1, At, B1); PG8_BAR; PG8_SCHED;
+            PG8_LDB(B0, 1, 0); PG8_LDB(B1, 1, 1); PG8_SCHED; PG8_LDA(At, 1, 0); PG8_STAGE(PG8_SA(0, 1), a2 + hstepA, voffA);
+            PG8_WAIT_V(8); PG8_WAIT_L(0); PG8_BAR; PG8_MMA(0, 0, At, B0); PG8_MMA(0, 1, At, B1); PG8_BAR; PG8_SCHED;
+            PG8_LDA(At, 1, 1); PG8_STAGE(PG8_SB(1, 0), b3, voffB); PG8_STAGE(PG8_SB(1, 1), b3 + hstepB, voffB); PG8_STAGE(PG8_SA(1, 0), a3, voffA);
+            PG8_WAIT_V(8); PG8_WAIT_L(0); PG8_BAR; PG8_MMA(1, 0, At, B0); PG8_MMA(1, 1, At, B1); PG8_BAR; PG8_SCHED;
+            } else {
+            PG8_LDB(B0, 0, 0); PG8_SCHED; PG8_LDA(At, 0, 0); PG8_STAGE(PG8_SA(1, 1), a1 + hstepA, voffA);
+            PG8_WAIT_L(8); PG8_BAR; PG8_WAIT_L(0); PG8_MMA(0, 0, At, B0); PG8_BAR; PG8_SCHED;
+            PG8_LDB(B1, 0, 1); PG8_STAGE(PG8_SB(0, 0), b2, voffB);
+            PG8_BAR; PG8_WAIT_L(0); PG8_MMA(0, 1, At, B1); PG8_BAR;
+            PG8_LDA(At, 0, 1); PG8_STAGE(PG8_SA(0, 0), a2, voffA);
+            PG8_BAR; PG8_WAIT_L(0); PG8_MMA(1, 0, At, B0); PG8_BAR; PG8_SCHED;
+            PG8_STAGE(PG8_SB(0, 1), b2 + hstepB, voffB);
+            PG8_WAIT_V(6); PG8_BAR; PG8_MMA(1, 1, At, B1); PG8_BAR;
+            PG8_LDB(B0, 1, 0); PG8_SCHED; PG8_LDA(At, 1, 0); PG8_STAGE(PG8_SA(0, 1), a2 + hstepA, voffA);
+            PG8_WAIT_L(8); PG8_BAR; PG8_WAIT_L(0); PG8_MMA(0, 0, At, B0); PG8_BAR; PG8_SCHED;
+            PG8_LDB(B1, 1, 1); PG8_STAGE(PG8_SB(1, 0), b3, voffB);
+            PG8_BAR; PG8_WAIT_L(0); PG8_MMA(0, 1, At, B1); PG8_BAR;
+            PG8_LDA(At, 1, 1); PG8_STAGE(PG8_SA(1, 0), a3, voffA);
+            PG8_BAR; PG8_WAIT_L(0); PG8_MMA(1, 0, At, B0); PG8_BAR; PG8_SCHED;
+            PG8_STAGE(PG8_SB(1, 1), b3 + hstepB, voffB);
+            PG8_WAIT_V(6); PG8_BAR; PG8_MMA(1, 1, At, B1); PG8_BAR;
+            }
+        }
+        if constexpr (ALIGN_EPI) { if (wr == 0) PG8_BAR; }
+        if constexpr (!Epi::AFTER_DRAIN) { E(acc, cur, wr, wc, fr, fq); S.done(cur); }
+        if (!has_next) break;
+#pragma unroll
+        for (int a = 0; a < 2; ++a)
+#pragma unroll
+            for (int b = 0; b < 2; ++b)
+#pragma unroll
+                for (int m = 0; m < 4; ++m)
+#pragma unroll
+                    for (int n = 0; n < 2; ++n) acc[a][b][m][n] = (f32x4){0.f, 0.f, 0.f, 0.f};
+        cur = nxt; cA = nA; cB = nB; ++ui;
+        if constexpr (ALIGN_EPI) { if (wr == 1) PG8_BAR; }
+    }
+    PG8_WAIT_V(0);
+    if constexpr (!ALIGN_EPI) { if (wr == 0) PG8_BAR; }
+    PG8_BAR;
+    if constexpr (Epi::AFTER_DRAIN) { E.fused(acc, cur, wr, wc, fr, fq, lds, wid, lane); S.done(cur); }
+#undef PG8_SA
+#undef PG8_SB
+#undef PG8_STAGE
+#undef PG8_LDA
+#undef PG8_LDB
+#undef PG8_MMA
+#undef PG8_WAIT_V
+#undef PG8_WAIT_L
+#undef PG8_BAR
+#undef PG8_SCHED
+}
+}
+
 struct EpiHid {
     bf16_t* H;
-    DEV void run(f32x4 (&acc)[4][4], int R0, int C0, int fr, int fq) const {
-#pragma unroll
-        for (int n = 0; n < 4; ++n)
-#pragma unroll
-            for (int m = 0; m < 4; ++m) {
-                const int c = C0 + n * 16 + 4 * fq, r = R0 + m * 16 + fr;
-                f32x4 a = acc[m][n];
-#pragma unroll
-                for (int j = 0; j < 4; ++j) a[j] = gelu_t(a[j]);
-                if (r < NCROWS) *(uint2*)(H + (size_t)r * 256 + c) = pk4(a);
-            }
-    }
-};
-template <int ACT>
-struct EpiBf {
-    bf16_t* O; int ldo;
     DEV void run(f32x4 (&acc)[8][4], int R0, int C0, int fr, int fq) const {
 #pragma unroll
         for (int n = 0; n < 4; ++n)
@@ -331,57 +407,130 @@
             for (int m = 0; m < 8; ++m) {
                 const int c = C0 + n * 16 + 4 * fq, r = R0 + m * 16 + fr;
                 f32x4 a = acc[m][n];
-                if (ACT == 1) {
-#pragma unroll
-                    for (int j = 0; j < 4; ++j) { const float v = fmaxf(a[j], 0.f); a[j] = v * v; }
+#pragma unroll
+                for (int j = 0; j < 4; ++j) a[j] = gelu_t(a[j]);
+                if (r < NCROWS) *(uint2*)(H + (size_t)r * 256 + c) = pk4(a);
+            }
+    }
+};
+#define PG8_EPI_HEAD static constexpr bool PERM = false, AFTER_DRAIN = false;
+#define PG8_FOR_TILES _Pragma("unroll") for (int ai = 0; ai < 2; ++ai) _Pragma("unroll") for (int bj = 0; bj < 2; ++bj) _Pragma("unroll") for (int m = 0; m < 4; ++m) _Pragma("unroll") for (int n = 0; n < 2; ++n)
+struct PEpiZA {
+    PG8_EPI_HEAD
+    bf16_t *ZA, *VST, *VWT; const float *ropec, *ropes;
+    DEV void operator()(const f32x4 (&acc)[2][2][4][2], const pg8::Unit& u, int wr, int wc, int fr, int fq) const {
+        asm volatile("" : "+v"(fr), "+v"(fq));
+        PG8_FOR_TILES {
+            const int row = u.pm * 256 + ai * 128 + wr * 64 + m * 16 + fr, col0 = u.pn * 256 + bj * 128 + wc * 32 + n * 16;
+            f32x4 a = acc[ai][bj][m][n];
+            if (u.pn == 17 || u.pn == 18) {
+                bf16_t* dst = (u.pn == 17) ? VST : VWT;
+                const int c = (col0 & 255) + 4 * fq, b = row >> 11, t = row & 2047;
+#pragma unroll
+                for (int j = 0; j < 4; ++j) { const int cc = c + j; dst[((size_t)((b * 4 + (cc >> 6)) * 64 + (cc & 63))) * S + t] = f2bf(a[j]); }
+            } else {
+                const bool rope = (col0 < 1024 || (col0 >= 1536 && col0 < 2048)) && ((col0 & 63) == 0);
+                if (rope) {
+                    const int t = row & 2047, i0 = 4 * (fq & 1);
+                    const float4 cs = *(const float4*)(ropec + t * 8 + i0), sn = *(const float4*)(ropes + t * 8 + i0);
+                    const float c4[4] = {cs.x, cs.y, cs.z, cs.w}, s4[4] = {sn.x, sn.y, sn.z, sn.w};
+#pragma unroll
+                    for (int j = 0; j < 4; ++j) {
+                        const float pr = __shfl_xor(a[j], 32);
+                        a[j] = (fq & 2) ? (a[j] * c4[j] + pr * s4[j]) : (a[j] * c4[j] - pr * s4[j]);
+                    }
                 }
-                if (ACT == 1) *(uint2*)(O + (size_t)(c >> 6) * ((size_t)16384 * 64) + (size_t)r * 64 + (c & 63)) = pk4(a);
-                else *(uint2*)(O + (size_t)r * ldo + c) = pk4(a);
-            }
+                int zc0 = col0;
+                if (col0 >= 4864) {
+                    zc0 = col0 - 512;
+#pragma unroll
+                    for (int j = 0; j < 4; ++j) a[j] = sigm(a[j]);
+                }
+                if (zc0 < ZW) *(uint2*)(ZA + (size_t)row * ZW + zc0 + 4 * fq) = pk4(a);
+            }
+        }
     }
 };
-struct EpiRes {
+struct PEpiMemKV {
+    PG8_EPI_HEAD
+    bf16_t *MK, *MVT;
+    DEV void operator()(const f32x4 (&acc)[2][2][4][2], const pg8::Unit& u, int wr, int wc, int fr, int fq) const {
+        asm volatile("" : "+v"(fr), "+v"(fq));
+        PG8_FOR_TILES {
+            const int r = u.pm * 256 + ai * 128 + wr * 64 + m * 16 + fr, c = u.pn * 256 + bj * 128 + wc * 32 + n * 16 + 4 * fq;
+            const int b = r >> 8, mm = r & 255;
+            const f32x4 a = acc[ai][bj][m][n];
+            if (u.pn == 0) { const int h = (c >> 6) & 3, d = c & 63; *(uint2*)(MK + ((size_t)(b * 4 + h) * 256 + mm) * 64 + d) = pk4(a); }
+            else {
+#pragma unroll
+                for (int j = 0; j < 4; ++j) { const int cc = c + j, h = (cc >> 6) & 3, d = cc & 63; MVT[((size_t)(b * 4 + h) * 64 + d) * 256 + mm] = f2bf(a[j]); }
+            }
+        }
+    }
+};
+template <int ACT>
+struct PEpiBf {
+    PG8_EPI_HEAD
+    bf16_t* O; int ldo;
+    DEV void operator()(const f32x4 (&acc)[2][2][4][2], const pg8::Unit& u, int wr, int wc, int fr, int fq) const {
+        asm volatile("" : "+v"(fr), "+v"(fq));
+        PG8_FOR_TILES {
+            const int r = u.pm * 256 + ai * 128 + wr * 64 + m * 16 + fr, c = u.pn * 256 + bj * 128 + wc * 32 + n * 16 + 4 * fq;
+            f32x4 a = acc[ai][bj][m][n];
+            if (ACT == 1) {
+#pragma unroll
+                for (int j = 0; j < 4; ++j) { const float v = fmaxf(a[j], 0.f); a[j] = v * v; }
+            }
+            *(uint2*)(O + (size_t)r * ldo + c) = pk4(a);
+        }
+    }
+};
+struct PEpiRes {
+    PG8_EPI_HEAD
     const float* R; float* O;
-    DEV void run(f32x4 (&acc)[8][4], int R0, int C0, int fr, int fq) const {
-#pragma unroll
-        for (int n = 0; n < 4; ++n)
-#pragma unroll
-            for (int m = 0; m < 8; ++m) {
-                const size_t o = (size_t)(R0 + m * 16 + fr) * 1024 + C0 + n * 16 + 4 * fq;
-                const f32x4 r = *(const f32x4*)(R + o);
-                *(f32x4*)(O + o) = r + acc[m][n];
-            }
+    DEV void operator()(const f32x4 (&acc)[2][2][4][2], const pg8::Unit& u, int wr, int wc, int fr, int fq) const {
+        asm volatile("" : "+v"(fr), "+v"(fq));
+        PG8_FOR_TILES {
+            const size_t o = (size_t)(u.pm * 256 + ai * 128 + wr * 64 + m * 16 + fr) * 1024 + u.pn * 256 + bj * 128 + wc * 32 + n * 16 + 4 * fq;
+            const f32x4 r = *(const f32x4*)(R + o);
+            *(f32x4*)(O + o) = r + acc[ai][bj][m][n];
+        }
     }
 };
-struct EpiMerge {
+struct PEpiMerge {
+    PG8_EPI_HEAD
     const bf16_t *ZA, *YX; bf16_t* Y;
-    DEV void run(f32x4 (&acc)[8][3], int R0, int C0, int fr, int fq) const {
-        const int ch = (C0 / 48) * 16 + 4 * fq;
-#pragma unroll
-        for (int m = 0; m < 8; ++m) {
-            const size_t row = (size_t)(R0 + m * 16 + fr);
-            const uint2 a = *(const uint2*)(ZA + row * ZW + C_Q + ch), b = *(const uint2*)(ZA + row * ZW + C_GR + ch), c = *(const uint2*)(YX + row * 1024 + ch);
-            f32x4 y;
-            y[0] = sigm(acc[m][0][0]) * lo_f(a.x) + sigm(acc[m][1][0]) * lo_f(b.x) + sigm(acc[m][2][0]) * lo_f(c.x);
-            y[1] = sigm(acc[m][0][1]) * hi_f(a.x) + sigm(acc[m][1][1]) * hi_f(b.x) + sigm(acc[m][2][1]) * hi_f(c.x);
-            y[2] = sigm(acc[m][0][2]) * lo_f(a.y) + sigm(acc[m][1][2]) * lo_f(b.y) + sigm(acc[m][2][2]) * lo_f(c.y);
-            y[3] = sigm(acc[m][0][3]) * hi_f(a.y) + sigm(acc[m][1][3]) * hi_f(b.y) + sigm(acc[m][2][3]) * hi_f(c.y);
-            *(uint2*)(Y + (size_t)(ch >> 6) * ((size_t)16384 * 64) + row * 64 + (ch & 63)) = pk4(y);
-        }
+    DEV void operator()(const f32x4 (&acc)[2][2][4][2], const pg8::Unit& u, int wr, int wc, int fr, int fq) const {
+        asm volatile("" : "+v"(fr), "+v"(fq));
+        const int ch = u.pn * 64 + wc * 16 + 4 * fq;
+#pragma unroll
+        for (int ai = 0; ai < 2; ++ai)
+#pragma unroll
+            for (int m = 0; m < 4; ++m) {
+                const size_t row = (size_t)(u.pm * 256 + ai * 128 + wr * 64 + m * 16 + fr);
+                const uint2 a = *(const uint2*)(ZA + row * ZW + C_Q + ch), b = *(const uint2*)(ZA + row * ZW + C_GR + ch), c = *(const uint2*)(YX + row * 1024 + ch);
+                const f32x4 g0 = acc[ai][0][m][0], g1 = acc[ai][0][m][1], g2 = acc[ai][1][m][0];
+                f32x4 y;
+                y[0] = sigm(g0[0]) * lo_f(a.x) + sigm(g1[0]) * lo_f(b.x) + sigm(g2[0]) * lo_f(c.x);
+                y[1] = sigm(g0[1]) * hi_f(a.x) + sigm(g1[1]) * hi_f(b.x) + sigm(g2[1]) * hi_f(c.x);
+                y[2] = sigm(g0[2]) * lo_f(a.y) + sigm(g1[2]) * lo_f(b.y) + sigm(g2[2]) * lo_f(c.y);
+                y[3] = sigm(g0[3]) * hi_f(a.y) + sigm(g1[3]) * hi_f(b.y) + sigm(g2[3]) * hi_f(c.y);
+                *(uint2*)(Y + row * 1024 + ch) = pk4(y);
+            }
     }
 };
 
 DEV bool tile_map(int idx, int NT, int& pm, int& pn) {
-    const int x = idx & 7, pl = (idx >> 3) & 7, pmid = (idx >> 6) & 7, st = idx >> 9;
+    const int x = idx & 7, pl = (idx >> 3) & 3, pmid = (idx >> 5) & 7, st = idx >> 8;
     pm = pmid * 8 + x;
-    pn = st * 8 + pl;
+    pn = st * 4 + pl;
     return pn < NT;
 }
-DEV int tile_count(int NT) { return ((NT + 7) / 8) * 512; }
+DEV int tile_count(int NT) { return ((NT + 3) / 4) * 256; }
 
 DEV void cmp2_job(const Params& P, int job) {
     char* aux = (char*)P.out;
-    const int lane = threadIdx.x & 63, w = threadIdx.x >> 6;
+    const int lane = threadIdx.x & 63, w = (threadIdx.x & 255) >> 6;
     const int wj = job * 4 + w;
     const int which = wj >= NCROWS ? 1 : 0;
     const int r = wj - which * NCROWS;
@@ -855,7 +1004,10 @@
         if (lane == 0) atomicOr(&sSel[32], wun);
     }
     __syncthreads();
-    const unsigned uni = sSel[32];
+    __shared__ unsigned s_xuni[2];
+    if (tid == 0) s_xuni[threadIdx.x >> 8] = sSel[32];
+    __syncthreads();
+    const unsigned uni = s_xuni[0] | s_xuni[1];
     const int jmax = (t0 + 31) >> 6;
     {
         AttnAcc st; attn_init(st);
@@ -978,139 +1130,97 @@
 }
 constexpr size_t W_BAR = 252 * MiB;
 
-constexpr int NPHASE = 11;
-constexpr int SMEM_BYTES = 55296;
+constexpr int HALF_SMEM = 56320;
+constexpr int SMEM_BYTES = 131072;
+
+extern __shared__ __attribute__((aligned(16))) char dyn_smem[];
+#define RUN_PG8(EPI_T, EPI_OBJ, A_, LDA_, BT_, LDB_, M_, N_, K_) { pg8::Gemm g_; g_.A = (A_); g_.Bt = (BT_); g_.M = (M_); g_.N = (N_); g_.K = (K_); g_.lda = (LDA_); g_.ldb = (LDB_); \
+        pg8::StaticOrder so_; so_.init((M_), (N_), (int)gridDim.x, (int)blockIdx.x); __syncthreads(); \
+        pg8::gemm_phase<EPI_T, pg8::StaticOrder, true, true>((PG8_LAS unsigned char*)dyn_smem, g_, so_, (EPI_OBJ)); __syncthreads(); }
 
 template <int PH, bool DRY = false>
 DEV void run_phase(const Params& P, char* smem) {
-    const int nb = gridDim.x, bid = blockIdx.x;
+    const int nb = gridDim.x, bid = blockIdx.x, sub = opaque_tid512() >> 8;
+    char* hsm = smem + sub * HALF_SMEM;
     char* aux = (char*)P.out;
     char* ws = P.ws;
     bf16_t* ZA = (bf16_t*)(ws + W_ZA);
     if (PH == 0) {
-        for (int job = bid; job < 4800 + 4096 + 512 + 64; job += nb) {
-            int j = job;
-            if (j < 4800) {
+        for (int pj = bid; pj < (5088 + 4096 + 512 + 64) / 2; pj += nb) {
+            int j = 2 * pj + sub;
+            if (j < 5088) {
                 bool done = false;
 #define TR(SRC, LD, DSTOFF, KK, NN, MAP, BLK)                                                                                  \
     if (!done) { const int nrt = (NN) / 64, nt = nrt * ((KK) / 64);                                                              \
-        if (j < nt) { transpose_tile((SRC), (LD), (bf16_t*)(aux + (DSTOFF)), (KK), (j % nrt) * 64, (j / nrt) * 64, (MAP), smem, (BLK) ? (NN) : 0); done = true; } else j -= nt; }
-                TR(P.w_in, 7984, O_WTA, 1024, 4992, 1, 1)
-                TR(P.w_in, 7984, O_WTB, 1024, 3072, 2, 1)
-                TR(P.w_up, 4096, O_WTUP, 1024, 4096, 0, 1)
-                TR(P.w_down, 1024, O_WTDN, 4096, 1024, 0, 1)
-                TR(P.w_o, 1024, O_WTO, 1024, 1024, 0, 1)
+        if (j < nt) { transpose_tile((SRC), (LD), (bf16_t*)(aux + (DSTOFF)), (KK), (j % nrt) * 64, (j / nrt) * 64, (MAP), hsm, (BLK) ? (NN) : 0); done = true; } else j -= nt; }
+                TR(P.w_in, 7984, O_WTA, 1024, 5120, 1, 0)
+                TR(P.w_in, 7984, O_WTB, 1024, 4096, 2, 0)
+                TR(P.w_up, 4096, O_WTUP, 1024, 4096, 0, 0)
+                TR(P.w_down, 1024, O_WTDN, 4096, 1024, 0, 0)
+                TR(P.w_o, 1024, O_WTO, 1024, 1024, 0, 0)
                 TR(P.w_xo, 1024, O_WTXO, 256, 1024, 0, 0)
                 TR(P.w_mkv, 512, O_WTMKV, 1024, 512, 0, 0)
                 TR(P.wk1, 256, O_WTCK1, 2048, 256, 0, 0)
                 TR(P.wv1, 256, O_WTCV1, 2048, 256, 0, 0)
 #undef TR
                 if (!done) {
-                    if (j < 16) transpose_tile(P.w_a + j * 4096, 64, (bf16_t*)(aux + O_WAT) + j * 4096, 64, 0, 0, 0, smem);
-                    else { j -= 16; transpose_tile(P.w_i + j * 4096, 64, (bf16_t*)(aux + O_WIT) + j * 4096, 64, 0, 0, 0, smem); }
+                    if (j < 16) transpose_tile(P.w_a + j * 4096, 64, (bf16_t*)(aux + O_WAT) + j * 4096, 64, 0, 0, 0, hsm);
+                    else { j -= 16; transpose_tile(P.w_i + j * 4096, 64, (bf16_t*)(aux + O_WIT) + j * 4096, 64, 0, 0, 0, hsm); }
                 }
                 continue;
             }
-            j -= 4800;
-            if (j < 4096) { rownorm<false>(P.x, P.g_mix, (bf16_t*)(ws + W_U), nullptr, j * 4 + (threadIdx.x >> 6), true); continue; }
+            j -= 5088;
+            if (j < 4096) { rownorm<false>(P.x, P.g_mix, (bf16_t*)(ws + W_U), nullptr, j * 4 + (opaque_tid() >> 6)); continue; }
             j -= 4096;
-            if (j < 512) { rownorm<false>(P.mem, P.g_mem, (bf16_t*)(aux + O_MEMN), nullptr, j * 4 + (threadIdx.x >> 6)); continue; }
+            if (j < 512) { rownorm<false>(P.mem, P.g_mem, (bf16_t*)(aux + O_MEMN), nullptr, j * 4 + (opaque_tid() >> 6)); continue; }
             j -= 512;
             rope_job((float*)(aux + O_ROPEC), (float*)(aux + O_ROPES), j);
         }
     } else if (PH == 1) {
-        const int nA = tile_count(39);
-        for (int job = bid; job < 32 + nA; job += nb) {
+        { PEpiMemKV ep; ep.MK = (bf16_t*)(aux + O_MEMK); ep.MVT = (bf16_t*)(aux + O_MEMVT);
+          RUN_PG8(PEpiMemKV, ep, (const bf16_t*)(aux + O_MEMN), 1024, (const bf16_t*)(aux + O_WTMKV), 1024, 2048, 512, 1024) }
+        { PEpiZA ep; ep.ZA = ZA; ep.VST = (bf16_t*)(ws + W_VST); ep.VWT = (bf16_t*)(ws + W_VWT); ep.ropec = (const float*)(aux + O_ROPEC); ep.ropes = (const float*)(aux + O_ROPES);
+          RUN_PG8(PEpiZA, ep, (const bf16_t*)(ws + W_U), 1024, (const bf16_t*)(aux + O_WTA), 1024, 16384, 5120, 1024) }
+    } else if (PH == 2) {
+        for (int job = bid; job < 32 + 256 + 256; job += nb) {
             if (job < 32) {
-                ALPlain al; al.A = (const bf16_t*)(aux + O_MEMN); al.lda = 1024; al.ks = 64;
-                const int pm = job & 7, pn = job >> 3;
-                if (pn < 2) { EpiMemKV<true> ep{(bf16_t*)(aux + O_MEMK), (bf16_t*)(aux + O_MEMVT)}; gemm_tile<8, 4, true>(al, (const bf16_t*)(aux + O_WTMKV), 1024, 64, 1024, pm, pn, ep, smem); }
-                else { EpiMemKV<false> ep{(bf16_t*)(aux + O_MEMK), (bf16_t*)(aux + O_MEMVT)}; gemm_tile<8, 4, false>(al, (const bf16_t*)(aux + O_WTMKV), 1024, 64, 1024, pm, pn, ep, smem); }
-            } else {
-                int pm, pn;
-                if (!tile_map(job - 32, 39, pm, pn)) continue;
-                ALPlain al; al.A = (const bf16_t*)(ws + W_U); al.lda = 64; al.ks = 16384 * 64;
-                if (pn < 35) { EpiZA<true> ep{ZA, (bf16_t*)(ws + W_VST), (bf16_t*)(ws + W_VWT), (const float*)(aux + O_ROPEC), (const float*)(aux + O_ROPES)};
-                    gemm_tile<8, 4, true>(al, (const bf16_t*)(aux + O_WTA), 64, 4992 * 64, 1024, pm, pn, ep, smem); }
-                else { EpiZA<false> ep{ZA, (bf16_t*)(ws + W_VST), (bf16_t*)(ws + W_VWT), (const float*)(aux + O_ROPEC), (const float*)(aux + O_ROPES)};
-                    gemm_tile<8, 4, false>(al, (const bf16_t*)(aux + O_WTA), 64, 4992 * 64, 1024, pm, pn, ep, smem); }
-            }
-        }
-    } else if (PH == 2) {
-        for (int job = bid; job < 1280; job += nb) {
-            if (job < 128) {
-                const int j = job, which = j >> 6, pm = (j & 63) >> 1, pn = j & 1;
-                float* sPos = (float*)(smem + 36864);
+                const int which = job >> 4, pm = job & 15;
+                float* sPos = (float*)(smem + 73728);
                 __syncthreads();
-                { const float* pg = which ? P.cpv : P.cpk; const int t8 = threadIdx.x * 8; *(float4*)(sPos + t8) = *(const float4*)(pg + t8); *(float4*)(sPos + t8 + 4) = *(const float4*)(pg + t8 + 4); }
+                if (threadIdx.x < 256) { const float* pg = which ? P.cpv : P.cpk; const int t8 = threadIdx.x * 8; *(float4*)(sPos + t8) = *(const float4*)(pg + t8); *(float4*)(sPos + t8 + 4) = *(const float4*)(pg + t8 + 4); }
                 ALCmp al; al.ZA = ZA; al.spos = sPos; al.colbase = which ? C_VC : C_KC;
                 EpiHid ep{(bf16_t*)(aux + (which ? O_HIDV : O_HIDK))};
-                gemm_tile<4, 4, true>(al, (const bf16_t*)(aux + (which ? O_WTCV1 : O_WTCK1)), 2048, 64, 2048, pm, pn, ep, smem);
-            } else if (job < 640) rnn_job(P, job - 128, smem, DRY);
-            else if (job < 1024) xattn_job(P, job - 640, smem, DRY);
-            else if (job >= 1152) xattn_job(P, job - 1152 + 384, smem, DRY);
+                gemm_tile<8, 4, true>(al, (const bf16_t*)(aux + (which ? O_WTCV1 : O_WTCK1)), 2048, 64, 2048, pm, 0, ep, smem);
+            } else if (job < 288) rnn_job(P, 2 * (job - 32) + sub, hsm, DRY);
+            else xattn_job(P, 2 * (job - 288) + sub, hsm, DRY);
         }
     } else if (PH == 3) {
-        for (int job = bid; job < 2032; job += nb) cmp2_job(P, job);
+        for (int pj = bid; pj < 1016; pj += nb) cmp2_job(P, 2 * pj + sub);
     } else if (PH == 4) {
-        for (int job = bid; job < 2048 + 512; job += nb) {
-            if (job < 2048) nsa_job(P, job, smem, DRY);
-            else if (!DRY) {
-                int pm, pn;
-                if (!tile_map(job - 2048, 8, pm, pn)) continue;
-                ALPlain al; al.A = ZA + C_QX; al.lda = ZW; al.ks = 64;
-                EpiBf<0> ep{(bf16_t*)(ws + W_YX), 1024};
-                gemm_tile<8, 4, true>(al, (const bf16_t*)(aux + O_WTXO), 256, 64, 256, pm, pn, ep, smem);
-            }
-        }
+        for (int job = bid; job < 1024; job += nb) nsa_job(P, 2 * job + sub, hsm, DRY);
+        if (!DRY) { PEpiBf<0> ep; ep.O = (bf16_t*)(ws + W_YX); ep.ldo = 1024;
+          RUN_PG8(PEpiBf<0>, ep, ZA + C_QX, ZW, (const bf16_t*)(aux + O_WTXO), 256, 16384, 1024, 256) }
     } else if (PH == 5) {
-        for (int job = bid; job < tile_count(32); job += nb) {
-            int pm, pn;
-            if (!tile_map(job, 32, pm, pn)) continue;
-            ALPlain al; al.A = (const bf16_t*)(ws + W_U); al.lda = 64; al.ks = 16384 * 64;
-            EpiMerge ep{ZA, (const bf16_t*)(ws + W_YX), (bf16_t*)(ws + W_Y)};
-            gemm_tile<8, 3, true>(al, (const bf16_t*)(aux + O_WTB), 64, 3072 * 64, 1024, pm, pn, ep, smem);
-        }
+        { PEpiMerge ep; ep.ZA = ZA; ep.YX = (const bf16_t*)(ws + W_YX); ep.Y = (bf16_t*)(ws + W_Y);
+          RUN_PG8(PEpiMerge, ep, (const bf16_t*)(ws + W_U), 1024, (const bf16_t*)(aux + O_WTB), 1024, 16384, 4096, 1024) }
     } else if (PH == 6) {
-        for (int job = bid; job < tile_count(8); job += nb) {
-            int pm, pn;
-            if (!tile_map(job, 8, pm, pn)) continue;
-            ALPlain al; al.A = (const bf16_t*)(ws + W_Y); al.lda = 64; al.ks = 16384 * 64;
-            EpiRes ep{P.x, (float*)(ws + W_H)};
-            gemm_tile<8, 4, true>(al, (const bf16_t*)(aux + O_WTO), 64, 1024 * 64, 1024, pm, pn, ep, smem);
-        }
+        { PEpiRes ep; ep.R = P.x; ep.O = (float*)(ws + W_H);
+          RUN_PG8(PEpiRes, ep, (const bf16_t*)(ws + W_Y), 1024, (const bf16_t*)(aux + O_WTO), 1024, 16384, 1024, 1024) }
     } else if (PH == 7) {
-        for (int job = bid; job < 4096; job += nb) rownorm<false>((const float*)(ws + W_H), P.g_mlp, (bf16_t*)(ws + W_VN), nullptr, job * 4 + (threadIdx.x >> 6), true);
+        for (int pj = bid; pj < 2048; pj += nb) rownorm<false>((const float*)(ws + W_H), P.g_mlp, (bf16_t*)(ws + W_VN), nullptr, (2 * pj + sub) * 4 + (opaque_tid() >> 6));
     } else if (PH == 8) {
-        for (int job = bid; job < tile_count(32); job += nb) {
-            int pm, pn;
-            if (!tile_map(job, 32, pm, pn)) continue;
-            ALPlain al; al.A = (const bf16_t*)(ws + W_VN); al.lda = 64; al.ks = 16384 * 64;
-            EpiBf<1> ep{(bf16_t*)(ws + W_HID), 4096};
-            gemm_tile<8, 4, true>(al, (const bf16_t*)(aux + O_WTUP), 64, 4096 * 64, 1024, pm, pn, ep, smem);
-        }
+        { PEpiBf<1> ep; ep.O = (bf16_t*)(ws + W_HID); ep.ldo = 4096;
+          RUN_PG8(PEpiBf<1>, ep, (const bf16_t*)(ws + W_VN), 1024, (const bf16_t*)(aux + O_WTUP), 1024, 16384, 4096, 1024) }
     } else if (PH == 9) {
-        for (int job = bid; job < tile_count(8); job += nb) {
-            int pm, pn;
-            if (!tile_map(job, 8, pm, pn)) continue;
-            ALPlain al; al.A = (const bf16_t*)(ws + W_HID); al.lda = 64; al.ks = 16384 * 64;
-            EpiRes ep{(const float*)(ws + W_H), (float*)(ws + W_H)};
-            gemm_tile<8, 4, true>(al, (const bf16_t*)(aux + O_WTDN), 64, 1024 * 64, 4096, pm, pn, ep, smem);
-        }
+        { PEpiRes ep; ep.R = (const float*)(ws + W_H); ep.O = (float*)(ws + W_H);
+          RUN_PG8(PEpiRes, ep, (const bf16_t*)(ws + W_HID), 4096, (const bf16_t*)(aux + O_WTDN), 4096, 16384, 1024, 4096) }
     } else if (PH == 10) {
-        for (int job = bid; job < 4096; job += nb) rownorm<true>((const float*)(ws + W_H), P.g_final, nullptr, P.out, job * 4 + (threadIdx.x >> 6));
-    }
-}
-
-#if MULTI
-template <int PH>
-__global__ void __launch_bounds__(256, 2) phase_kernel(Params P) {
-    __shared__ __attribute__((aligned(16))) char smem[SMEM_BYTES];
-    run_phase<PH>(P, smem);
-}
-#else
-__global__ void __launch_bounds__(256, 2) mega_kernel(Params P) {
-    __shared__ __attribute__((aligned(16))) char smem[SMEM_BYTES];
+        for (int pj = bid; pj < 2048; pj += nb) rownorm<true>((const float*)(ws + W_H), P.g_final, nullptr, P.out, (2 * pj + sub) * 4 + (opaque_tid() >> 6));
+    }
+}
+
+__global__ void __launch_bounds__(512, 2) mega_kernel(Params P) {
+    char* smem = dyn_smem;
     cg::grid_group grid = cg::this_grid();
     __shared__ uint4 xb_words;
     if (threadIdx.x == 0) xb_words = make_uint4(0u, 0u, 0u, 0u);
@@ -1127,7 +1237,6 @@
     if (REP == 11) { GSYNC(); GSYNC(); GSYNC(); GSYNC(); GSYNC(); GSYNC(); GSYNC(); GSYNC(); GSYNC(); GSYNC(); }
     run_phase<10>(P, smem);
 }
-#endif
 
 extern "C" void kernel_launch(void* const* d_in, const int* in_sizes, int n_in, void* d_out, int out_size, void* d_ws, size_t ws_size,
                               hipStream_t stream) {
@@ -1136,33 +1245,19 @@
     for (int i = 0; i < 25; ++i) pp[i] = (const float*)d_in[i];
     P.out = (float*)d_out;
     P.ws = (char*)d_ws;
-#if MULTI
-    const int G = 1024;
-    phase_kernel<0><<<G, 256, 0, stream>>>(P);
-    phase_kernel<1><<<G, 256, 0, stream>>>(P);
-    phase_kernel<2><<<G, 256, 0, stream>>>(P);
-    phase_kernel<3><<<G, 256, 0, stream>>>(P);
-    phase_kernel<4><<<G, 256, 0, stream>>>(P);
-    phase_kernel<5><<<G, 256, 0, stream>>>(P);
-    phase_kernel<6><<<G, 256, 0, stream>>>(P);
-    phase_kernel<7><<<G, 256, 0, stream>>>(P);
-    phase_kernel<8><<<G, 256, 0, stream>>>(P);
-    phase_kernel<9><<<G, 256, 0, stream>>>(P);
-    phase_kernel<10><<<G, 256, 0, stream>>>(P);
-#else
     static int grid_blocks = 0;
     if (!grid_blocks) {
         int dev = 0, cus = 0, per_cu = 0;
         hipGetDevice(&dev);
         hipDeviceGetAttribute(&cus, hipDeviceAttributeMultiprocessorCount, dev);
-        hipOccupancyMaxActiveBlocksPerMultiprocessor(&per_cu, mega_kernel, 256, 0);
-        if (per_cu > 2) per_cu = 2;
+        hipFuncSetAttribute((const void*)mega_kernel, hipFuncAttributeMaxDynamicSharedMemorySize, SMEM_BYTES);
+        hipOccupancyMaxActiveBlocksPerMultiprocessor(&per_cu, mega_kernel, 512, SMEM_BYTES);
+        if (per_cu > 1) per_cu = 1;
         if (per_cu < 1) per_cu = 1;
         grid_blocks = cus * per_cu;
     }
     hipMemsetAsync((char*)d_ws + W_BAR, 0, XCD_BAR_WORDS * 4, stream);
     void* args[] = {&P};
-    hipError_t e = hipLaunchCooperativeKernel((void*)mega_kernel, dim3(grid_blocks), dim3(256), args, 0, stream);
+    hipError_t e = hipLaunchCooperativeKernel((void*)mega_kernel, dim3(grid_blocks), dim3(512), args, SMEM_BYTES, stream);
     if (e != hipSuccess) fprintf(stderr, "cooperative launch failed: %s (grid %d)\n", hipGetErrorString(e), grid_blocks);
-#endif
-}
+}
```

Result: faster. 1.256 ms (-11.2%).
